# Kernel tuning notes

Hardware: AMD Instinct MI355X
Metric: run time of the kernel (lower is better)

Reference implementation:

```python
"""Two-layer hybrid decoder trunk with interleaved token mixers and adaLN conditioning.

Layer 0: adaLN-RMSNorm -> mLSTM matrix memory (chunkwise-parallel, stabilised) -> gated residual
         adaLN-RMSNorm -> squared-ReLU MLP -> gated residual
Layer 1: adaLN-RMSNorm -> Griffin recurrent block (conv4 + RG-LRU, GeLU gate branch) -> gated residual
         adaLN-RMSNorm -> squared-ReLU MLP -> gated residual
Final RMSNorm with learned gain.

Inputs:  x (BATCH, SEQ, D_MODEL) float32, c (BATCH, D_MODEL) float32, per-layer weights.
Output:  (BATCH, SEQ, D_MODEL).
"""
import jax, jax.numpy as jnp
from jax import lax

D_MODEL = 2048
BATCH = 4
SEQ = 4096
DEPTH = 2

N_MIXERS = 2
N_LAYERS_A = (DEPTH + 1) // 2
N_LAYERS_B = DEPTH // 2

H_A = 8
QK_W = D_MODEL // 2
V_W = D_MODEL
DQK = QK_W // H_A
DV = V_W // H_A
CHUNK = 128
IN_A = 2 * QK_W + 2 * V_W + 2 * H_A

D_RNN = D_MODEL
N_BLOCKS = 8
BLOCK_W = D_RNN // N_BLOCKS
CONV_W = 4
RG_C = 8.0

D_FF = 4 * D_MODEL

EPS = 1e-6


def rms_norm(x):
    xf = x.astype(jnp.float32)
    return (xf * lax.rsqrt(jnp.mean(xf * xf, axis=-1, keepdims=True) + EPS)).astype(x.dtype)


def ada_modulate(x, c, w, b):
    mod = jax.nn.silu(c) @ w + b
    shift, scale, gate = jnp.split(mod, 3, axis=-1)
    h = rms_norm(x) * (1.0 + scale[:, None, :]) + shift[:, None, :]
    return h, gate[:, None, :]


def mlstm_chunkwise(q, k, v, li, lf):
    B, H, S, _ = q.shape
    nc = S // CHUNK

    def chunks(t):
        return jnp.moveaxis(t.reshape(B, H, nc, CHUNK, *t.shape[3:]), 2, 0)

    tri = jnp.tril(jnp.ones((CHUNK, CHUNK), dtype=bool))

    def step(carry, xs):
        C, n, m = carry
        qc, kc, vc, lic, lfc = xs
        b = jnp.cumsum(lfc, axis=-1)
        d = b[..., :, None] - b[..., None, :] + lic[..., None, :]
        d = jnp.where(tri, d, -jnp.inf)
        inter = b + m[..., None]
        m_t = jnp.maximum(inter, jnp.max(d, axis=-1))
        w_inter = jnp.exp(inter - m_t)
        p = jnp.exp(d - m_t[..., None]) * jnp.einsum("bhtd,bhsd->bhts", qc, kc)
        num = (w_inter[..., None] * jnp.einsum("bhtd,bhde->bhte", qc, C)
               + jnp.einsum("bhts,bhse->bhte", p, vc))
        den = w_inter * jnp.einsum("bhtd,bhd->bht", qc, n) + jnp.sum(p, axis=-1)
        h = num / jnp.maximum(jnp.abs(den), jnp.exp(-m_t))[..., None]
        b_last = b[..., -1]
        g = b_last[..., None] - b + lic
        m_new = jnp.maximum(b_last + m, jnp.max(g, axis=-1))
        wk = jnp.exp(g - m_new[..., None])
        decay = jnp.exp(b_last + m - m_new)
        C_new = decay[..., None, None] * C + jnp.einsum("bhs,bhsd,bhse->bhde", wk, kc, vc)
        n_new = decay[..., None] * n + jnp.einsum("bhs,bhsd->bhd", wk, kc)
        return (C_new, n_new, m_new), h

    init = (jnp.zeros((B, H, DQK, DV), jnp.float32),
            jnp.zeros((B, H, DQK), jnp.float32),
            jnp.zeros((B, H), jnp.float32))
    _, hs = lax.scan(step, init, (chunks(q), chunks(k), chunks(v), chunks(li), chunks(lf)))
    return jnp.moveaxis(hs, 0, 2).reshape(B, H, S, DV)


def mlstm_mixer(h, w_in, b_gate, norm_g, w_out):
    B, S, _ = h.shape
    proj = h @ w_in
    q, k, v, o, ig, fg = jnp.split(
        proj, [QK_W, 2 * QK_W, 2 * QK_W + V_W, 2 * QK_W + 2 * V_W, 2 * QK_W + 2 * V_W + H_A], axis=-1)
    q = q.reshape(B, S, H_A, DQK).transpose(0, 2, 1, 3).astype(jnp.float32) * (DQK ** -0.5)
    k = k.reshape(B, S, H_A, DQK).transpose(0, 2, 1, 3).astype(jnp.float32)
    v = v.reshape(B, S, H_A, DV).transpose(0, 2, 1, 3).astype(jnp.float32)
    li = (ig.astype(jnp.float32) + b_gate[0].astype(jnp.float32)).transpose(0, 2, 1)
    lf = jax.nn.log_sigmoid(fg.astype(jnp.float32) + b_gate[1].astype(jnp.float32)).transpose(0, 2, 1)
    hh = mlstm_chunkwise(q, k, v, li, lf).transpose(0, 2, 1, 3)
    hh = hh * lax.rsqrt(jnp.mean(hh * hh, axis=-1, keepdims=True) + EPS)
    hh = hh.reshape(B, S, V_W) * norm_g.astype(jnp.float32)
    return (hh.astype(h.dtype) * jax.nn.sigmoid(o)) @ w_out


def _lin_combine(e1, e2):
    a1, b1 = e1
    a2, b2 = e2
    return a1 * a2, a2 * b1 + b2


def rglru_mixer(h, w_in, conv_w, conv_b, w_ra, b_ra, w_ri, b_ri, lam, w_out):
    B, S, _ = h.shape
    xb, gb = jnp.split(h @ w_in, 2, axis=-1)
    xb = lax.conv_general_dilated(
        xb, conv_w[:, None, :], window_strides=(1,), padding=[(CONV_W - 1, 0)],
        dimension_numbers=("NWC", "WIO", "NWC"), feature_group_count=D_RNN) + conv_b
    xf = xb.astype(jnp.float32)
    xblk = xf.reshape(B, S, N_BLOCKS, BLOCK_W)
    r = jax.nn.sigmoid(jnp.einsum("bsnc,ncd->bsnd", xblk, w_ra.astype(jnp.float32)).reshape(B, S, D_RNN)
                       + b_ra.astype(jnp.float32))
    i = jax.nn.sigmoid(jnp.einsum("bsnc,ncd->bsnd", xblk, w_ri.astype(jnp.float32)).reshape(B, S, D_RNN)
                       + b_ri.astype(jnp.float32))
    log_a = -RG_C * r * jax.nn.softplus(-lam.astype(jnp.float32))
    a = jnp.exp(log_a)
    u = jnp.sqrt(-jnp.expm1(2.0 * log_a)) * (i * xf)
    _, hs = lax.associative_scan(_lin_combine, (a, u), axis=1)
    y = hs.astype(h.dtype) * jax.nn.gelu(gb)
    return y @ w_out


def sq_relu_mlp(h, w1, w2):
    return jnp.square(jax.nn.relu(h @ w1)) @ w2


def setup_inputs(seed: int = 0) -> dict:
    key = jax.random.key(seed)
    ks = jax.random.split(key, 20)
    f32 = jnp.float32
    nrm = lambda k, shape, scale: jax.random.normal(k, shape, f32) * scale
    s_rg = jax.random.uniform(ks[16], (N_LAYERS_B, D_RNN), f32, 0.9, 0.999) ** (1.0 / RG_C)
    return {
        "x": nrm(ks[0], (BATCH, SEQ, D_MODEL), 1.0),
        "c": nrm(ks[1], (BATCH, D_MODEL), 1.0),
        "ada_w": nrm(ks[2], (DEPTH, 2, D_MODEL, 3 * D_MODEL), 0.5 * D_MODEL ** -0.5),
        "ada_b": nrm(ks[3], (DEPTH, 2, 3 * D_MODEL), 0.02),
        "a_w_in": nrm(ks[4], (N_LAYERS_A, D_MODEL, IN_A), D_MODEL ** -0.5),
        "a_b_gate": jnp.stack([
            nrm(ks[5], (N_LAYERS_A, H_A), 0.1),
            3.0 + 3.0 * jax.random.uniform(ks[6], (N_LAYERS_A, H_A), f32)], axis=1),
        "a_norm_g": 1.0 + nrm(ks[7], (N_LAYERS_A, V_W), 0.02),
        "a_w_out": nrm(ks[8], (N_LAYERS_A, V_W, D_MODEL), V_W ** -0.5),
        "b_w_in": nrm(ks[9], (N_LAYERS_B, D_MODEL, 2 * D_RNN), D_MODEL ** -0.5),
        "b_conv_w": nrm(ks[10], (N_LAYERS_B, CONV_W, D_RNN), CONV_W ** -0.5),
        "b_conv_b": nrm(ks[11], (N_LAYERS_B, D_RNN), 0.02),
        "b_w_ra": nrm(ks[12], (N_LAYERS_B, N_BLOCKS, BLOCK_W, BLOCK_W), BLOCK_W ** -0.5),
        "b_b_ra": nrm(ks[13], (N_LAYERS_B, D_RNN), 0.02),
        "b_w_ri": nrm(ks[14], (N_LAYERS_B, N_BLOCKS, BLOCK_W, BLOCK_W), BLOCK_W ** -0.5),
        "b_b_ri": nrm(ks[15], (N_LAYERS_B, D_RNN), 0.02),
        "b_lam": jnp.log(s_rg / (1.0 - s_rg)),
        "b_w_out": nrm(ks[17], (N_LAYERS_B, D_RNN, D_MODEL), D_RNN ** -0.5),
        "mlp_w1": nrm(ks[18], (DEPTH, D_MODEL, D_FF), D_MODEL ** -0.5),
        "mlp_w2": nrm(ks[19], (DEPTH, D_FF, D_MODEL), D_FF ** -0.5),
        "final_g": 1.0 + nrm(jax.random.fold_in(key, 99), (D_MODEL,), 0.02),
    }


def reference(x, c, ada_w, ada_b, a_w_in, a_b_gate, a_norm_g, a_w_out,
              b_w_in, b_conv_w, b_conv_b, b_w_ra, b_b_ra, b_w_ri, b_b_ri, b_lam, b_w_out,
              mlp_w1, mlp_w2, final_g):
    for layer in range(DEPTH):
        slot = layer // N_MIXERS
        h, gate = ada_modulate(x, c, ada_w[layer, 0], ada_b[layer, 0])
        if layer % N_MIXERS == 0:
            y = mlstm_mixer(h, a_w_in[slot], a_b_gate[slot], a_norm_g[slot], a_w_out[slot])
        else:
            y = rglru_mixer(h, b_w_in[slot], b_conv_w[slot], b_conv_b[slot], b_w_ra[slot], b_b_ra[slot],
                            b_w_ri[slot], b_b_ri[slot], b_lam[slot], b_w_out[slot])
        x = x + gate * y
        h, gate = ada_modulate(x, c, ada_w[layer, 1], ada_b[layer, 1])
        x = x + gate * sq_relu_mlp(h, mlp_w1[layer], mlp_w2[layer])
    return rms_norm(x) * final_g
```

## Files before the change

### kernel.hip

```cpp
#include <hip/hip_runtime.h>
#include <hip/hip_cooperative_groups.h>
#include <cstdio>
namespace cg = cooperative_groups;

#define LAS __attribute__((address_space(3)))
typedef unsigned short bf16_t;
typedef short bf16x8 __attribute__((ext_vector_type(8)));
typedef float f32x4 __attribute__((ext_vector_type(4)));
typedef float f32x2 __attribute__((ext_vector_type(2)));
typedef unsigned u32x4 __attribute__((ext_vector_type(4)));
typedef unsigned u32x2 __attribute__((ext_vector_type(2)));

constexpr int DM = 2048, NBATCH = 4, SEQ = 4096, MTOK = NBATCH * SEQ, DFF = 8192;
constexpr int NH = 8, DQK = 128, DV = 256, CH = 128, NCHUNK = SEQ / CH, INA = 6160;
constexpr int SCH = 32, SCL = SEQ / SCH;
constexpr float EPS = 1e-6f;

constexpr size_t OFF_MOD = 0;
constexpr size_t SZ_MOD = 4ull * 4 * 6144 * 4;
constexpr size_t OFF_BAR = OFF_MOD + SZ_MOD;
constexpr size_t SZ_BAR = 3456 * 4;
constexpr size_t OFF_MOD64 = OFF_BAR + 16384;
constexpr size_t SZ_MOD64 = 4ull * 4 * 6144 * 8;
constexpr size_t OFF_CNT = OFF_MOD64 + SZ_MOD64;
constexpr size_t SZ_CNT = 4ull * 64 * 256;
constexpr size_t OFF_WG16 = OFF_CNT + SZ_CNT;
constexpr size_t OFF_SCAN = OFF_WG16 + 16ull * 2048 * 2;
constexpr size_t OFF_LI = OFF_SCAN + 2ull * 4 * SCH * 2048 * 4;
constexpr size_t OFF_LF = OFF_LI + 4ull * 8 * 4096 * 4;
constexpr size_t OFF_XCH = OFF_LF + 4ull * 8 * 4096 * 4;
constexpr size_t SZ_XCH1 = 64ull * 256 * 8 * 4;
constexpr size_t OFF_W = 8ull << 20;
static_assert(OFF_XCH + 4 * SZ_XCH1 <= OFF_W, "ctl region");
constexpr size_t OFF_W_AIN = OFF_W;
constexpr size_t OFF_W_AOUT = OFF_W_AIN + 6144ull * 2048 * 2;
constexpr size_t OFF_W_BIN = OFF_W_AOUT + 2048ull * 2048 * 2;
constexpr size_t OFF_W_BOUT = OFF_W_BIN + 4096ull * 2048 * 2;
constexpr size_t OFF_W_GATE = OFF_W_BOUT + 2048ull * 2048 * 2;
constexpr size_t OFF_W_1 = OFF_W_GATE + 4096ull * 256 * 2;
constexpr size_t OFF_W_2 = OFF_W_1 + 2ull * 8192 * 2048 * 2;
constexpr size_t OFF_XR = OFF_W_2 + 2ull * 8192 * 2048 * 2;
constexpr size_t OFF_SCR = OFF_XR + (size_t)MTOK * DM * 4;
constexpr size_t SZ_ROWB = (size_t)MTOK * DM * 2;
constexpr size_t S0_HB = OFF_SCR, S0_Q = S0_HB + SZ_ROWB, S0_K = S0_Q + SZ_ROWB / 2, S0_KT = S0_K + SZ_ROWB / 2, S0_VT = S0_KT + SZ_ROWB / 2,
                 S0_O = S0_VT + SZ_ROWB, S0_HH = S0_O + SZ_ROWB, S0_END = S0_HH + 2 * SZ_ROWB, S0_AB = S0_HB;
constexpr size_t SM_U = OFF_SCR + SZ_ROWB, SM_HB = OFF_SCR + 5 * SZ_ROWB;
constexpr size_t S1_HB = OFF_SCR, S1_XB = S1_HB + SZ_ROWB, S1_GB = S1_XB + SZ_ROWB, S1_XC = S1_GB + SZ_ROWB, S1_A = S1_XC + SZ_ROWB  , S1_AB = S1_XC;
constexpr size_t WS_NEED = S0_END;

constexpr int L_XB = 148864;
constexpr int LDS_BYTES = L_XB + 64;

typedef __bf16 bf16x2_t __attribute__((ext_vector_type(2)));
__device__ __forceinline__ unsigned cvt_pk_bf16(float lo, float hi) { const bf16x2_t r = __builtin_convertvector((f32x2){lo, hi}, bf16x2_t); return __builtin_bit_cast(unsigned, r); }
__device__ __forceinline__ float bf_lo(unsigned w) { return __uint_as_float(w << 16); }
__device__ __forceinline__ float bf_hi(unsigned w) { return __uint_as_float(w & 0xffff0000u); }
__device__ __forceinline__ float wave_sum(float v) {
#pragma unroll
    for (int o = 1; o < 64; o <<= 1) v += __shfl_xor(v, o);
    return v;
}
__device__ __forceinline__ float sigmoidf_(float x) { return 1.0f / (1.0f + __expf(-x)); }
__device__ __forceinline__ int opaque_tid() { int t = threadIdx.x; asm volatile("" : "+v"(t)); return t; }
#define LDS_FENCE() asm volatile("s_waitcnt lgkmcnt(0)" ::: "memory")
#define WG_BARRIER() do { asm volatile("s_waitcnt vmcnt(0) lgkmcnt(0)" ::: "memory"); __builtin_amdgcn_s_barrier(); asm volatile("" ::: "memory"); } while (0)
#define WG_BARRIER_LDS() do { asm volatile("s_waitcnt lgkmcnt(0)" ::: "memory"); __builtin_amdgcn_s_barrier(); asm volatile("" ::: "memory"); } while (0)


#define XB_TMO      128
#define XB_XCNT(j)  (256  + 64 * (j))
#define XB_XSUB(j)  (1280 + 64 * (j))
#define XB_XGEN(j)  (2304 + 64 * (j))
#define XB_TOP      3328
#define XB_TOPGEN   3392
#define XB_SPIN_CAP (1u << 20)
__device__ __forceinline__ unsigned xb_ld(unsigned* p)              { return __hip_atomic_load(p, __ATOMIC_RELAXED, __HIP_MEMORY_SCOPE_AGENT); }
__device__ __forceinline__ unsigned xb_add(unsigned* p, unsigned v) { return __hip_atomic_fetch_add(p, v, __ATOMIC_RELAXED, __HIP_MEMORY_SCOPE_AGENT); }
__device__ __forceinline__ unsigned xb_xcc_id() { return (unsigned)__builtin_amdgcn_s_getreg((3 << 11) | 20) & 0xFu; }
#define XB_SPIN(cond, bar) do { unsigned _sp = 0; while (cond) { __builtin_amdgcn_s_sleep(1); \
    if ((++_sp & 255u) == 0u) { if (xb_ld(&(bar)[XB_TMO])) break; if (_sp > XB_SPIN_CAP) { atomicAdd(&(bar)[XB_TMO], 1u); break; } } } } while (0)
struct XcdBarrier { unsigned* bar; unsigned x; volatile LAS unsigned* st; };
__device__ __forceinline__ XcdBarrier xcd_barrier_post(unsigned* bar, volatile LAS unsigned* st) {
    XcdBarrier b; b.bar = bar; b.x = xb_xcc_id(); b.st = st;
    if (threadIdx.x == 0) (void)xb_add(&bar[XB_XCNT(b.x)], 1u);
    return b;
}
__device__ __forceinline__ void xcd_barrier_complete(unsigned* bar, unsigned x, unsigned& nloc, unsigned& nx) {
    const unsigned G = gridDim.x * gridDim.y * gridDim.z;
    unsigned sum, cnt, mine, sp = 0u;
    for (;;) {
        sum = 0u; cnt = 0u; mine = 0u;
#pragma unroll
        for (unsigned j = 0; j < 16; ++j) { const unsigned c = xb_ld(&bar[XB_XCNT(j)]); sum += c; cnt += (c > 0u) ? 1u : 0u; mine = (j == x) ? c : mine; }
        if (sum == G) break;
        __builtin_amdgcn_s_sleep(1);
        if ((++sp & 255u) == 0u) { if (xb_ld(&bar[XB_TMO])) break; if (sp > XB_SPIN_CAP) { atomicAdd(&bar[XB_TMO], 1u); break; } }
    }
    nloc = mine > 0u ? mine : 1u; nx = cnt > 0u ? cnt : 1u;
}
__device__ __forceinline__ void xcd_barrier(const XcdBarrier& b) {
    asm volatile("s_waitcnt vmcnt(0)" ::: "memory");
    __syncthreads();
    if (threadIdx.x == 0) {
        unsigned* bar = b.bar;
        __builtin_amdgcn_s_waitcnt(0);
        unsigned nloc = b.st[0], nx = b.st[1];
        if (nloc == 0u) { xcd_barrier_complete(bar, b.x, nloc, nx); b.st[0] = nloc; b.st[1] = nx; }
        const unsigned old = xb_add(&bar[XB_XSUB(b.x)], 1u);
        const unsigned gen = old / nloc;
        if (old + 1u == (gen + 1u) * nloc) {
            __builtin_amdgcn_fence(__ATOMIC_RELEASE, "agent");
            asm volatile("s_waitcnt vmcnt(0)" ::: "memory");
            const unsigned og = xb_add(&bar[XB_TOP], 1u);
            const unsigned tg = og / nx;
            if (og + 1u == (tg + 1u) * nx) xb_add(&bar[XB_TOPGEN], 1u);
            else XB_SPIN(xb_ld(&bar[XB_TOPGEN]) == tg, bar);
            __builtin_amdgcn_fence(__ATOMIC_ACQUIRE, "agent");
            xb_add(&bar[XB_XGEN(b.x)], 1u);
            asm volatile("s_waitcnt vmcnt(0)" ::: "memory");
        } else {
            XB_SPIN(xb_ld(&bar[XB_XGEN(b.x)]) == gen, bar);
            __builtin_amdgcn_fence(__ATOMIC_ACQUIRE, "agent");
            asm volatile("s_waitcnt vmcnt(0)" ::: "memory");
        }
    }
    __syncthreads();
}

struct Params {
    const float *x, *c, *ada_w, *ada_b, *a_w_in, *a_b_gate, *a_norm_g, *a_w_out, *b_w_in, *b_conv_w, *b_conv_b, *b_w_ra, *b_b_ra, *b_w_ri, *b_b_ri, *b_lam,
        *b_w_out, *mlp_w1, *mlp_w2, *final_g;
    float* out;
    unsigned char* ws;
};

constexpr int BM = 256, BK = 64, HALF = 128, HTB = HALF * BK * 2, NXCD = 8, WGM = 8;
__device__ __forceinline__ int lds_byte(int r, int c) { const int st = (r >> 4) * 2 + (c >> 5), rr = r & 15, cc = c & 31, ob = rr * 64 + cc * 2; return st * 1024 + (ob ^ (((ob >> 9) & 1) << 5)); }
__device__ __forceinline__ void stage_rc(int b, int& R, int& C) { const int st = b / 1024, sb = b % 1024, swz = sb ^ (((sb >> 9) & 1) << 5); R = (st >> 1) * 16 + swz / 64; C = (st & 1) * 32 + (swz % 64) / 2; }
__device__ __forceinline__ int perm32(int rho) { const int n = rho >> 4, i = rho & 15; return 8 * (i >> 2) + 4 * n + (i & 3); }
struct Unit { int pm, pn; };
struct StaticOrder {
    int nM, nN, nwg, G, c;
    __device__ void init(int M, int N, int G_, int c_) { nM = M / BM; nN = N / BM; nwg = nM * nN; G = G_; c = c_; }
    __device__ bool next(int i, Unit& u) const {
        const long L = (long)i * G + c; if (L >= nwg) return false;
        int wgid = (int)L; { const int q = nwg / NXCD, r = nwg % NXCD, xcd = wgid % NXCD, off = wgid / NXCD; wgid = (xcd < r ? xcd * (q + 1) : r * (q + 1) + (xcd - r) * q) + off; }
        const int nig = WGM * nN, gid = wgid / nig, fm = gid * WGM, gsz = (nM - fm) < WGM ? (nM - fm) : WGM;
        u.pm = fm + ((wgid % nig) % gsz); u.pn = (wgid % nig) / gsz; return true;
    }
};

template <class Epi>
__device__ __forceinline__ void gemm_phase(LAS unsigned char* lds, const bf16_t* A, int lda, const bf16_t* Bt, int ldb, int M, int N, int K, int asel, const Epi& E, const int fixed_round = -1) {
    const int tid = opaque_tid(), wid = __builtin_amdgcn_readfirstlane(tid >> 6), lane = tid & 63, wr = wid >> 2, wc = wid & 3, fr = lane & 15, fq = lane >> 4;
    const int nt = K / BK;
    constexpr bool NOSWAP = Epi::NOSWAP;
    StaticOrder S; S.init(M, N, gridDim.x, blockIdx.x);
    unsigned voffA[2], voffB[2];
#pragma unroll
    for (int i = 0; i < 2; ++i) { int R, C; stage_rc(tid * 16 + i * 8192, R, C); const int Rb = Epi::PERM ? ((R & ~31) + perm32(R & 31)) : R;
        voffA[i] = (unsigned)(R * lda + C) * 2u; voffB[i] = (unsigned)(Rb * ldb + C) * 2u; }
    const size_t kstep = (size_t)(BK * 2);
    const size_t hstepA = (size_t)HALF * lda * 2, hstepB = (size_t)HALF * ldb * 2;
    const size_t tstepA = 2 * hstepA, tstepB = 2 * hstepB;
    const unsigned ldsw = (unsigned)wid * 1024u;
    const int aoff = lds_byte(wr * 64 + fr, fq * 8), boff = lds_byte(wc * 32 + fr, fq * 8);
#define PG8_SA(b, h) (((b) * 2 + (h)) * HTB)
#define PG8_SB(b, h) ((4 + (b) * 2 + (h)) * HTB)
#define PG8_STAGE(bufoff, gbase, voff) do { _Pragma("unroll") for (int _i = 0; _i < 2; ++_i) \
        __builtin_amdgcn_global_load_lds((const unsigned*)((const char*)(gbase) + (voff)[_i]), (LAS unsigned*)(lds + (bufoff) + ldsw + _i * 8192), 16, 0, 0); } while (0)
#define PG8_LDA(dst, b, h) do { _Pragma("unroll") for (int m = 0; m < 4; ++m) _Pragma("unroll") for (int k = 0; k < 2; ++k) dst[m][k] = *(const LAS bf16x8*)(lds + PG8_SA(b, h) + aoff + m * 2048 + k * 1024); } while (0)
#define PG8_LDB(dst, b, h) do { _Pragma("unroll") for (int n = 0; n < 2; ++n) _Pragma("unroll") for (int k = 0; k < 2; ++k) dst[n][k] = *(const LAS bf16x8*)(lds + PG8_SB(b, h) + boff + n * 2048 + k * 1024); } while (0)
#define PG8_MMA(ai, bj, At, Bt_) do { __builtin_amdgcn_s_setprio(1); _Pragma("unroll") for (int m = 0; m < 4; ++m) _Pragma("unroll") for (int n = 0; n < 2; ++n) _Pragma("unroll") for (int k = 0; k < 2; ++k) \
        acc[ai][bj][m][n] = NOSWAP ? __builtin_amdgcn_mfma_f32_16x16x32_bf16(At[m][k], Bt_[n][k], acc[ai][bj][m][n], 0, 0, 0) : __builtin_amdgcn_mfma_f32_16x16x32_bf16(Bt_[n][k], At[m][k], acc[ai][bj][m][n], 0, 0, 0); __builtin_amdgcn_s_setprio(0); } while (0)
#define PG8_WAIT_V(n) asm volatile("s_waitcnt vmcnt(" #n ")" ::: "memory")
#define PG8_WAIT_L(n) asm volatile("s_waitcnt lgkmcnt(" #n ")" ::: "memory")
#define PG8_BAR __builtin_amdgcn_s_barrier()
#define PG8_SCHED __builtin_amdgcn_sched_barrier(0)
#define PG8_ABASE(u_) ((const char*)A + (size_t)(u_).pm * tstepA + (asel ? (size_t)((u_).pn >> 1) * 512 : (size_t)0))
    Unit cur, nxt; int ui = 0;
    if (fixed_round < 0) { if (!S.next(0, cur)) return; }
    else { const int c = blockIdx.x; cur.pm = 32 * fixed_round + 4 * (c & 7) + (c >> 6); cur.pn = (c >> 3) & 7; }
    f32x4 acc[2][2][4][2];
#pragma unroll
    for (int a = 0; a < 2; ++a)
#pragma unroll
        for (int b = 0; b < 2; ++b)
#pragma unroll
            for (int m = 0; m < 4; ++m)
#pragma unroll
                for (int n = 0; n < 2; ++n) acc[a][b][m][n] = (f32x4){0.f, 0.f, 0.f, 0.f};
    bf16x8 At[4][2], B0[2][2], B1[2][2];
    const char* cA = PG8_ABASE(cur); const char* cB = (const char*)Bt + (size_t)cur.pn * tstepB;
    PG8_STAGE(PG8_SB(0, 0), cB, voffB); PG8_STAGE(PG8_SA(0, 0), cA, voffA); PG8_STAGE(PG8_SB(0, 1), cB + hstepB, voffB); PG8_STAGE(PG8_SA(0, 1), cA + hstepA, voffA);
    if (wr == 1) PG8_BAR;
    PG8_WAIT_V(4); PG8_BAR;
    PG8_STAGE(PG8_SB(1, 0), cB + kstep, voffB); PG8_STAGE(PG8_SA(1, 0), cA + kstep, voffA); PG8_STAGE(PG8_SB(1, 1), cB + hstepB + kstep, voffB);
    PG8_WAIT_V(6); PG8_BAR;
    for (;;) {
        const bool has_next = (fixed_round < 0) && S.next(ui + 1, nxt);
        const char* nA = has_next ? PG8_ABASE(nxt) : cA; const char* nB = has_next ? (const char*)Bt + (size_t)nxt.pn * tstepB : cB;
        for (int t = 0; t < nt; t += 2) {
            const bool last = (t == nt - 2);
            const char* a1 = cA + (size_t)(t + 1) * kstep;
            const char* a2 = last ? nA : cA + (size_t)(t + 2) * kstep; const char* b2 = last ? nB : cB + (size_t)(t + 2) * kstep;
            const char* a3 = a2 + kstep; const char* b3 = b2 + kstep;
            PG8_LDB(B0, 0, 0); PG8_SCHED; PG8_LDA(At, 0, 0); PG8_STAGE(PG8_SA(1, 1), a1 + hstepA, voffA);
            PG8_WAIT_L(8); PG8_BAR; PG8_WAIT_L(0); PG8_MMA(0, 0, At, B0); PG8_BAR; PG8_SCHED;
            PG8_LDB(B1, 0, 1); PG8_STAGE(PG8_SB(0, 0), b2, voffB);
            PG8_BAR; PG8_WAIT_L(0); PG8_MMA(0, 1, At, B1); PG8_BAR;
            PG8_LDA(At, 0, 1); PG8_STAGE(PG8_SA(0, 0), a2, voffA);
            PG8_BAR; PG8_WAIT_L(0); PG8_MMA(1, 0, At, B0); PG8_BAR; PG8_SCHED;
            PG8_STAGE(PG8_SB(0, 1), b2 + hstepB, voffB);
            PG8_WAIT_V(6); PG8_BAR; PG8_MMA(1, 1, At, B1); PG8_BAR;
            PG8_LDB(B0, 1, 0); PG8_SCHED; PG8_LDA(At, 1, 0); PG8_STAGE(PG8_SA(0, 1), a2 + hstepA, voffA);
            PG8_WAIT_L(8); PG8_BAR; PG8_WAIT_L(0); PG8_MMA(0, 0, At, B0); PG8_BAR; PG8_SCHED;
            PG8_LDB(B1, 1, 1); PG8_STAGE(PG8_SB(1, 0), b3, voffB);
            PG8_BAR; PG8_WAIT_L(0); PG8_MMA(0, 1, At, B1); PG8_BAR;
            PG8_LDA(At, 1, 1); PG8_STAGE(PG8_SA(1, 0), a3, voffA);
            PG8_BAR; PG8_WAIT_L(0); PG8_MMA(1, 0, At, B0); PG8_BAR; PG8_SCHED;
            PG8_STAGE(PG8_SB(1, 1), b3 + hstepB, voffB);
            PG8_WAIT_V(6); PG8_BAR; PG8_MMA(1, 1, At, B1); PG8_BAR;
        }
        if constexpr (!Epi::AFTER_DRAIN) E(acc, cur, wr, wc, fr, fq);
        if (!has_next) break;
#pragma unroll
        for (int a = 0; a < 2; ++a)
#pragma unroll
            for (int b = 0; b < 2; ++b)
#pragma unroll
                for (int m = 0; m < 4; ++m)
#pragma unroll
                    for (int n = 0; n < 2; ++n) acc[a][b][m][n] = (f32x4){0.f, 0.f, 0.f, 0.f};
        cur = nxt; cA = nA; cB = nB; ++ui;
    }
    PG8_WAIT_V(0);
    if (wr == 0) PG8_BAR;
    PG8_BAR;
    if constexpr (Epi::AFTER_DRAIN) E.fused(acc, cur, wr, wc, fr, fq, lds);
#undef PG8_SA
#undef PG8_SB
#undef PG8_STAGE
#undef PG8_LDA
#undef PG8_LDB
#undef PG8_MMA
#undef PG8_WAIT_V
#undef PG8_WAIT_L
#undef PG8_BAR
#undef PG8_SCHED
#undef PG8_ABASE
}

typedef f32x4 AccT[2][2][4][2];

template <bool IN_F32>
struct EpiResid {
    static constexpr bool PERM = true, NOSWAP = false, AFTER_DRAIN = false;
    const void* Xin; bf16_t* Xout; const float* gate;
    __device__ __forceinline__ void operator()(const AccT& acc, const Unit& u, int wr, int wc, int fr, int fq) const {
        const int row0 = u.pm * BM + wr * 64 + fr, col0 = u.pn * BM + wc * 32 + 8 * fq;
        const float* g = gate + (u.pm >> 4) * 6144 + col0;
        f32x4 gv[2][2];
#pragma unroll
        for (int bj = 0; bj < 2; ++bj)
#pragma unroll
            for (int n = 0; n < 2; ++n) gv[bj][n] = *(const f32x4*)(g + bj * HALF + n * 4);
#pragma unroll
        for (int ai = 0; ai < 2; ++ai) {
            f32x4 xin[4][2][2];
#pragma unroll
            for (int m = 0; m < 4; ++m) { const size_t off = (size_t)(row0 + ai * HALF + m * 16) * DM + col0;
#pragma unroll
                for (int bj = 0; bj < 2; ++bj) {
                    if (IN_F32) { xin[m][bj][0] = *(const f32x4*)((const float*)Xin + off + bj * HALF); xin[m][bj][1] = *(const f32x4*)((const float*)Xin + off + bj * HALF + 4); }
                    else { const u32x4 w = *(const u32x4*)((const bf16_t*)Xin + off + bj * HALF);
                        xin[m][bj][0] = (f32x4){bf_lo(w.x), bf_hi(w.x), bf_lo(w.y), bf_hi(w.y)}; xin[m][bj][1] = (f32x4){bf_lo(w.z), bf_hi(w.z), bf_lo(w.w), bf_hi(w.w)}; } } }
            asm volatile("" ::: "memory");
#pragma unroll
            for (int m = 0; m < 4; ++m) { const size_t off = (size_t)(row0 + ai * HALF + m * 16) * DM + col0;
#pragma unroll
                for (int bj = 0; bj < 2; ++bj) { const f32x4 v0 = xin[m][bj][0] + gv[bj][0] * acc[ai][bj][m][0], v1 = xin[m][bj][1] + gv[bj][1] * acc[ai][bj][m][1];
                    u32x4 w; w.x = cvt_pk_bf16(v0[0], v0[1]); w.y = cvt_pk_bf16(v0[2], v0[3]); w.z = cvt_pk_bf16(v1[0], v1[1]); w.w = cvt_pk_bf16(v1[2], v1[3]);
                    *(u32x4*)(Xout + off + bj * HALF) = w; } }
            asm volatile("" ::: "memory");
        }
    }
};
template <bool IN_F32, bool FINAL>
struct EpiResidNorm {
    static constexpr bool PERM = true, NOSWAP = false, AFTER_DRAIN = true;
    const void* Xin; bf16_t* Xout; const float* gate; const float* modn; bf16_t* H; const float* fg; float* OUT; unsigned* X; unsigned* cnt;
    __device__ __forceinline__ void fused(AccT& acc, const Unit& u, int wr, int wc, int fr, int fq, LAS unsigned char* lds) const {
        const int tid = opaque_tid(), wid = tid >> 6, lane = tid & 63;
        const int row0 = u.pm * BM + wr * 64 + fr, col0 = u.pn * BM + wc * 32 + 8 * fq, bb = u.pm >> 4;
        LAS float* P = (LAS float*)lds; LAS float* Ssh = (LAS float*)(lds + 8192);
        {
            const float* g = gate + bb * 6144 + col0;
            f32x4 gv[2][2];
#pragma unroll
            for (int bj = 0; bj < 2; ++bj)
#pragma unroll
                for (int n = 0; n < 2; ++n) gv[bj][n] = *(const f32x4*)(g + bj * HALF + n * 4);
#pragma unroll
            for (int ai = 0; ai < 2; ++ai) {
                f32x4 xin[4][2][2];
#pragma unroll
                for (int m = 0; m < 4; ++m) { const size_t off = (size_t)(row0 + ai * HALF + m * 16) * DM + col0;
#pragma unroll
                    for (int bj = 0; bj < 2; ++bj) {
                        if (IN_F32) { xin[m][bj][0] = *(const f32x4*)((const float*)Xin + off + bj * HALF); xin[m][bj][1] = *(const f32x4*)((const float*)Xin + off + bj * HALF + 4); }
                        else { const u32x4 w = *(const u32x4*)((const bf16_t*)Xin + off + bj * HALF);
                            xin[m][bj][0] = (f32x4){bf_lo(w.x), bf_hi(w.x), bf_lo(w.y), bf_hi(w.y)}; xin[m][bj][1] = (f32x4){bf_lo(w.z), bf_hi(w.z), bf_lo(w.w), bf_hi(w.w)}; } } }
                asm volatile("" ::: "memory");
#pragma unroll
                for (int m = 0; m < 4; ++m) { const size_t off = (size_t)(row0 + ai * HALF + m * 16) * DM + col0;
#pragma unroll
                    for (int bj = 0; bj < 2; ++bj) { const f32x4 v0 = xin[m][bj][0] + gv[bj][0] * acc[ai][bj][m][0], v1 = xin[m][bj][1] + gv[bj][1] * acc[ai][bj][m][1];
                        u32x4 w; w.x = cvt_pk_bf16(v0[0], v0[1]); w.y = cvt_pk_bf16(v0[2], v0[3]); w.z = cvt_pk_bf16(v1[0], v1[1]); w.w = cvt_pk_bf16(v1[2], v1[3]);
                        if (!FINAL) *(u32x4*)(Xout + off + bj * HALF) = w;
                        acc[ai][bj][m][0] = (f32x4){bf_lo(w.x), bf_hi(w.x), bf_lo(w.y), bf_hi(w.y)}; acc[ai][bj][m][1] = (f32x4){bf_lo(w.z), bf_hi(w.z), bf_lo(w.w), bf_hi(w.w)}; } }
                asm volatile("" ::: "memory");
            }
        }
#pragma unroll
        for (int ai = 0; ai < 2; ++ai)
#pragma unroll
            for (int m = 0; m < 4; ++m) { float sq = 0.f;
#pragma unroll
                for (int bj = 0; bj < 2; ++bj)
#pragma unroll
                    for (int n = 0; n < 2; ++n) { const f32x4 x = acc[ai][bj][m][n]; sq += (x[0] * x[0] + x[1] * x[1]) + (x[2] * x[2] + x[3] * x[3]); }
                sq += __shfl_xor(sq, 16); sq += __shfl_xor(sq, 32);
                if (fq == 0) P[(ai * HALF + wr * 64 + m * 16 + fr) * 4 + wc] = sq; }
        WG_BARRIER_LDS();
        if (tid < 256) { const float t = (P[tid * 4] + P[tid * 4 + 1]) + (P[tid * 4 + 2] + P[tid * 4 + 3]);
            __hip_atomic_store(X + ((size_t)u.pm * 256 + tid) * 8 + u.pn, __float_as_uint(t), __ATOMIC_RELAXED, __HIP_MEMORY_SCOPE_AGENT); }
        asm volatile("s_waitcnt vmcnt(0)" ::: "memory");
        if (tid < 256 && lane == 0) __hip_atomic_fetch_add(cnt + 64 * u.pm, 1u, __ATOMIC_RELAXED, __HIP_MEMORY_SCOPE_AGENT);
        if (wid == 0) { unsigned spins = 0;
            while ((unsigned)__builtin_amdgcn_readfirstlane((int)__hip_atomic_load(cnt + 64 * u.pm, __ATOMIC_RELAXED, __HIP_MEMORY_SCOPE_AGENT)) < 32u) { __builtin_amdgcn_s_sleep(1); if (++spins > (1u << 22)) break; }
            __builtin_amdgcn_fence(__ATOMIC_ACQUIRE, "agent");
            asm volatile("s_waitcnt vmcnt(0)" ::: "memory"); }
        WG_BARRIER();
        if (tid < 256) { const unsigned* xp = X + ((size_t)u.pm * 256 + tid) * 8; float t = 0.f;
#pragma unroll
            for (int q = 0; q < 8; ++q) t += __uint_as_float(__hip_atomic_load(xp + q, __ATOMIC_RELAXED, __HIP_MEMORY_SCOPE_AGENT));
            Ssh[tid] = rsqrtf(t * (1.0f / DM) + EPS); }
        WG_BARRIER();
        f32x4 c0[2][2], c1[2][2];
#pragma unroll
        for (int bj = 0; bj < 2; ++bj)
#pragma unroll
            for (int n = 0; n < 2; ++n) { const int col = col0 + bj * HALF + n * 4;
                if (FINAL) { c0[bj][n] = *(const f32x4*)(fg + col); c1[bj][n] = (f32x4){0.f, 0.f, 0.f, 0.f}; }
                else { c0[bj][n] = *(const f32x4*)(modn + bb * 6144 + DM + col) + 1.0f; c1[bj][n] = *(const f32x4*)(modn + bb * 6144 + col); } }
#pragma unroll
        for (int ai = 0; ai < 2; ++ai)
#pragma unroll
            for (int m = 0; m < 4; ++m) { const int rl = ai * HALF + wr * 64 + m * 16 + fr; const float rstd = Ssh[rl]; const size_t off = (size_t)(row0 + ai * HALF + m * 16) * DM + col0;
#pragma unroll
                for (int bj = 0; bj < 2; ++bj) { const f32x4 o0 = acc[ai][bj][m][0] * rstd * c0[bj][0] + c1[bj][0], o1 = acc[ai][bj][m][1] * rstd * c0[bj][1] + c1[bj][1];
                    if (FINAL) { *(f32x4*)(OUT + off + bj * HALF) = o0; *(f32x4*)(OUT + off + bj * HALF + 4) = o1; }
                    else { u32x4 w; w.x = cvt_pk_bf16(o0[0], o0[1]); w.y = cvt_pk_bf16(o0[2], o0[3]); w.z = cvt_pk_bf16(o1[0], o1[1]); w.w = cvt_pk_bf16(o1[2], o1[3]);
                        *(u32x4*)(H + off + bj * HALF) = w; } } }
        WG_BARRIER_LDS();
    }
};
struct EpiSqRelu {
    static constexpr bool PERM = true, NOSWAP = false, AFTER_DRAIN = false;
    bf16_t* O;
    __device__ __forceinline__ void operator()(const AccT& acc, const Unit& u, int wr, int wc, int fr, int fq) const {
        const int row0 = u.pm * BM + wr * 64 + fr, col0 = u.pn * BM + wc * 32 + 8 * fq;
#pragma unroll
        for (int ai = 0; ai < 2; ++ai)
#pragma unroll
            for (int m = 0; m < 4; ++m) { bf16_t* rowp = O + (size_t)(row0 + ai * HALF + m * 16) * DFF + col0;
#pragma unroll
                for (int bj = 0; bj < 2; ++bj) { f32x4 v0 = acc[ai][bj][m][0], v1 = acc[ai][bj][m][1];
#pragma unroll
                    for (int j = 0; j < 4; ++j) { float a = fmaxf(v0[j], 0.f), b = fmaxf(v1[j], 0.f); v0[j] = a * a; v1[j] = b * b; }
                    u32x4 w; w.x = cvt_pk_bf16(v0[0], v0[1]); w.y = cvt_pk_bf16(v0[2], v0[3]); w.z = cvt_pk_bf16(v1[0], v1[1]); w.w = cvt_pk_bf16(v1[2], v1[3]);
                    *(u32x4*)(rowp + bj * HALF) = w; } }
    }
};
struct EpiProj {
    static constexpr bool PERM = true, NOSWAP = false, AFTER_DRAIN = false;
    bf16_t *Q, *Kn, *KT, *VT, *O; int pn_off;
    __device__ __forceinline__ void operator()(const AccT& acc, const Unit& u, int wr, int wc, int fr, int fq) const {
        const int row0 = u.pm * BM + wr * 64 + fr;
        const int pn = u.pn + pn_off;
        const int cl = wc * 32 + 8 * fq;
        if (pn < 8) {
            bf16_t* base = pn < 4 ? Q : Kn; const int colt = (pn & 3) * BM; const float sc = pn < 4 ? 0.08838834764831845f : 1.0f;
#pragma unroll
            for (int ai = 0; ai < 2; ++ai)
#pragma unroll
                for (int m = 0; m < 4; ++m) { bf16_t* rowp = base + (size_t)(row0 + ai * HALF + m * 16) * 1024 + colt + cl;
#pragma unroll
                    for (int bj = 0; bj < 2; ++bj) { const f32x4 v0 = acc[ai][bj][m][0] * sc, v1 = acc[ai][bj][m][1] * sc;
                        u32x4 w; w.x = cvt_pk_bf16(v0[0], v0[1]); w.y = cvt_pk_bf16(v0[2], v0[3]); w.z = cvt_pk_bf16(v1[0], v1[1]); w.w = cvt_pk_bf16(v1[2], v1[3]);
                        *(u32x4*)(rowp + bj * HALF) = w; } }
        }
        if (pn >= 16) {
            const int colt = (pn - 16) * BM;
#pragma unroll
            for (int ai = 0; ai < 2; ++ai)
#pragma unroll
                for (int m = 0; m < 4; ++m) { bf16_t* rowp = O + (size_t)(row0 + ai * HALF + m * 16) * DM + colt + cl;
#pragma unroll
                    for (int bj = 0; bj < 2; ++bj) { const f32x4 v0 = acc[ai][bj][m][0], v1 = acc[ai][bj][m][1];
                        u32x4 w; w.x = cvt_pk_bf16(v0[0], v0[1]); w.y = cvt_pk_bf16(v0[2], v0[3]); w.z = cvt_pk_bf16(v1[0], v1[1]); w.w = cvt_pk_bf16(v1[2], v1[3]);
                        *(u32x4*)(rowp + bj * HALF) = w; } }
        }
        if (pn >= 4 && pn < 16) {
            const bool isk = pn < 8;
            bf16_t* base = isk ? KT : VT;
            const int feat0 = (isk ? (pn - 4) : (pn - 8)) * BM;
            const int bb = u.pm >> 4; const int s0 = (u.pm & 15) * BM + wr * 64 + fr;
            const size_t bbase = (size_t)bb * (isk ? 1024 : 2048);
#pragma unroll
            for (int ai = 0; ai < 2; ++ai)
#pragma unroll
                for (int m = 0; m < 4; ++m) { const int s = s0 + ai * HALF + m * 16;
#pragma unroll
                    for (int bj = 0; bj < 2; ++bj)
#pragma unroll
                        for (int n = 0; n < 2; ++n)
#pragma unroll
                            for (int j = 0; j < 4; ++j) { const int feat = feat0 + bj * HALF + cl + 4 * n + j;
                                const unsigned w = cvt_pk_bf16(acc[ai][bj][m][n][j], 0.f);
                                base[(bbase + feat) * SEQ + s] = (bf16_t)(w & 0xffffu); } }
        }
    }
};
struct EpiVT {
    static constexpr bool PERM = false, NOSWAP = true, AFTER_DRAIN = false;
    bf16_t* VT;
    __device__ __forceinline__ void operator()(const AccT& acc, const Unit& u, int wr, int wc, int fr, int fq) const {
        const int bb = u.pm >> 4, s0 = (u.pm & 15) * BM + wr * 64 + 4 * fq, feat0 = u.pn * BM + wc * 32 + fr;
#pragma unroll
        for (int bj = 0; bj < 2; ++bj)
#pragma unroll
            for (int n = 0; n < 2; ++n) { bf16_t* fp = VT + ((size_t)bb * 2048 + feat0 + bj * HALF + n * 16) * SEQ + s0;
#pragma unroll
                for (int ai = 0; ai < 2; ++ai)
#pragma unroll
                    for (int m = 0; m < 4; ++m) { const f32x4 v = acc[ai][bj][m][n]; u32x2 w; w.x = cvt_pk_bf16(v[0], v[1]); w.y = cvt_pk_bf16(v[2], v[3]);
                        *(u32x2*)(fp + ai * HALF + m * 16) = w; } }
    }
};
struct EpiRgIn {
    static constexpr bool PERM = true, NOSWAP = false, AFTER_DRAIN = false;
    bf16_t *XB, *GB;
    __device__ __forceinline__ void operator()(const AccT& acc, const Unit& u, int wr, int wc, int fr, int fq) const {
        const int row0 = u.pm * BM + wr * 64 + fr; const bool isg = u.pn >= 8;
        bf16_t* base = isg ? GB : XB; const int col0 = (u.pn & 7) * BM + wc * 32 + 8 * fq;
#pragma unroll
        for (int ai = 0; ai < 2; ++ai)
#pragma unroll
            for (int m = 0; m < 4; ++m) { bf16_t* rowp = base + (size_t)(row0 + ai * HALF + m * 16) * DM + col0;
#pragma unroll
                for (int bj = 0; bj < 2; ++bj) { f32x4 v0 = acc[ai][bj][m][0], v1 = acc[ai][bj][m][1];
                    if (isg) {
#pragma unroll
                        for (int j = 0; j < 4; ++j) { float a = v0[j], b = v1[j];
                            const float ta = 1.5957691216057308f * (a + 0.044715f * a * a * a), tb = 1.5957691216057308f * (b + 0.044715f * b * b * b);
                            v0[j] = a * __builtin_amdgcn_rcpf(1.0f + __expf(-ta)); v1[j] = b * __builtin_amdgcn_rcpf(1.0f + __expf(-tb)); } }
                    u32x4 w; w.x = cvt_pk_bf16(v0[0], v0[1]); w.y = cvt_pk_bf16(v0[2], v0[3]); w.z = cvt_pk_bf16(v1[0], v1[1]); w.w = cvt_pk_bf16(v1[2], v1[3]);
                    *(u32x4*)(rowp + bj * HALF) = w; } }
    }
};
struct EpiGate {
    static constexpr bool PERM = false, NOSWAP = false, AFTER_DRAIN = false;
    const bf16_t* XC; const float *b_ra, *b_ri, *lam; unsigned* AU;
    __device__ __forceinline__ void operator()(const AccT& acc, const Unit& u, int wr, int wc, int fr, int fq) const {
        const int row0 = u.pm * BM + wr * 64 + fr, ch0 = u.pn * HALF + wc * 32 + 4 * fq;
#pragma unroll
        for (int n = 0; n < 2; ++n) {
            u32x2 xw[2][4];
#pragma unroll
            for (int ai = 0; ai < 2; ++ai)
#pragma unroll
                for (int m = 0; m < 4; ++m) xw[ai][m] = *(const u32x2*)(XC + (size_t)(row0 + ai * HALF + m * 16) * DM + ch0 + 16 * n);
            const f32x4 bra = *(const f32x4*)(b_ra + ch0 + 16 * n), bri = *(const f32x4*)(b_ri + ch0 + 16 * n), l = *(const f32x4*)(lam + ch0 + 16 * n);
            f32x4 sp;
#pragma unroll
            for (int j = 0; j < 4; ++j) sp[j] = -8.0f * log1pf(__expf(-l[j]));
#pragma unroll
            for (int ai = 0; ai < 2; ++ai)
#pragma unroll
                for (int m = 0; m < 4; ++m) { const size_t off = (size_t)(row0 + ai * HALF + m * 16) * DM + ch0 + 16 * n;
                    const f32x4 rp = acc[ai][0][m][n] + bra, ip = acc[ai][1][m][n] + bri;
                    const u32x2 w = xw[ai][m]; const float xv[4] = {bf_lo(w.x), bf_hi(w.x), bf_lo(w.y), bf_hi(w.y)};
                    u32x4 o;
#pragma unroll
                    for (int j = 0; j < 4; ++j) { const float r = __builtin_amdgcn_rcpf(1.0f + __expf(-rp[j])), ig = __builtin_amdgcn_rcpf(1.0f + __expf(-ip[j])); const float la = sp[j] * r; const float d = 1.0f - __expf(la);
                        o[j] = cvt_pk_bf16(d, __builtin_amdgcn_sqrtf(fmaxf(d * (2.0f - d), 0.f)) * (ig * xv[j])); }
                    *(u32x4*)(AU + off) = o; }
        }
    }
};

__device__ __forceinline__ void transpose_item(const float* src, int ldsrc, bf16_t* dst, int lddst, int kt, int ntile, LAS float* scr, int lane) {
    const int k0 = kt * 64, n0 = ntile * 64, l16 = lane & 15, l4 = lane >> 4;
    f32x4 tv[16];
#pragma unroll
    for (int i = 0; i < 16; ++i) tv[i] = *(const f32x4*)(src + (size_t)(k0 + l4 + 4 * i) * ldsrc + n0 + 4 * l16);
#pragma unroll
    for (int i = 0; i < 16; ++i) { const int kk = l4 + 4 * i; const f32x4 v = tv[i];
        LAS float* d = scr + kk * 65 + 4 * l16; d[0] = v[0]; d[1] = v[1]; d[2] = v[2]; d[3] = v[3]; }
    LDS_FENCE();
    const int c = lane & 7;
#pragma unroll
    for (int j = 0; j < 8; ++j) { const int n = (lane >> 3) + 8 * j; const LAS float* s = scr + (8 * c) * 65 + n;
        u32x4 o; o.x = cvt_pk_bf16(s[0], s[65]); o.y = cvt_pk_bf16(s[2 * 65], s[3 * 65]); o.z = cvt_pk_bf16(s[4 * 65], s[5 * 65]); o.w = cvt_pk_bf16(s[6 * 65], s[7 * 65]);
        *(u32x4*)(dst + (size_t)(n0 + n) * lddst + k0 + 8 * c) = o; }
    LDS_FENCE();
}
__device__ __forceinline__ void gemv_item(const Params& p, unsigned long long* MOD, int it, LAS float* scr, int lane) {
    const int mat = it / 1536, rem = it % 1536, cb = rem >> 6, ks = rem & 63, k0 = ks * 32, n0 = cb * 256 + 4 * lane;
#pragma unroll
    for (int i = 0; i < 2; ++i) { const int idx = lane + 64 * i, b = idx >> 5, kk = idx & 31; const float cv = p.c[b * DM + k0 + kk]; scr[idx] = cv / (1.0f + __expf(-cv)); }
    LDS_FENCE();
    const float* W = p.ada_w + (size_t)mat * DM * 6144 + (size_t)k0 * 6144 + n0;
    f32x4 a0 = {0, 0, 0, 0}, a1 = a0, a2 = a0, a3 = a0;
#pragma unroll 16
    for (int kk = 0; kk < 32; ++kk) { const f32x4 w = *(const f32x4*)(W + (size_t)kk * 6144);
        a0 += w * scr[kk]; a1 += w * scr[32 + kk]; a2 += w * scr[64 + kk]; a3 += w * scr[96 + kk]; }
    if (ks == 0) { const f32x4 bv = *(const f32x4*)(p.ada_b + mat * 6144 + n0); a0 += bv; a1 += bv; a2 += bv; a3 += bv; }
    unsigned long long* o = MOD + (size_t)mat * 4 * 6144 + n0;
#pragma unroll
    for (int j = 0; j < 4; ++j) { atomicAdd(o + j, (unsigned long long)__float2ll_rn(a0[j] * 1099511627776.0f)); atomicAdd(o + 6144 + j, (unsigned long long)__float2ll_rn(a1[j] * 1099511627776.0f));
        atomicAdd(o + 2 * 6144 + j, (unsigned long long)__float2ll_rn(a2[j] * 1099511627776.0f)); atomicAdd(o + 3 * 6144 + j, (unsigned long long)__float2ll_rn(a3[j] * 1099511627776.0f)); }
    LDS_FENCE();
}
__device__ __forceinline__ void phase0(const Params& p, LAS unsigned char* lds, const bool do_gemv = true) {
    const int tid = opaque_tid(), lane = tid & 63, wave = __builtin_amdgcn_readfirstlane(tid >> 6);
    const int G = gridDim.x, gw = blockIdx.x * 8 + wave, NGW = G * 8;
    LAS float* scr = (LAS float*)(lds + wave * 16640);
    unsigned char* ws = p.ws;
    { bf16_t* WG16 = (bf16_t*)(ws + OFF_WG16);
      for (int idx = blockIdx.x * 512 + tid; idx < 16 * 2048; idx += G * 512) { const int g = idx & 15, k = idx >> 4;
          const unsigned w = cvt_pk_bf16(p.a_w_in[(size_t)k * INA + 6144 + g], 0.f); WG16[g * 2048 + k] = (bf16_t)(w & 0xffffu); } }
    constexpr int I_GEMV = 6144, I_AIN = 32 * 96, I_SQ = 32 * 32, I_BIN = 32 * 64, I_MLP = 32 * 128, I_GATE = 256;
    constexpr int NITEMS = I_GEMV + I_AIN + 2 * I_SQ + I_BIN + 4 * I_MLP + I_GATE;
    unsigned long long* MOD = (unsigned long long*)(ws + OFF_MOD64);
    for (int it = gw; it < NITEMS; it += NGW) {
        int r = it;
        if (r < I_GEMV) { if (do_gemv) gemv_item(p, MOD, r, scr, lane); continue; } r -= I_GEMV;
        if (r < I_AIN) { transpose_item(p.a_w_in, INA, (bf16_t*)(ws + OFF_W_AIN), 2048, r / 96, r % 96, scr, lane); continue; } r -= I_AIN;
        if (r < I_SQ) { transpose_item(p.a_w_out, 2048, (bf16_t*)(ws + OFF_W_AOUT), 2048, r / 32, r % 32, scr, lane); continue; } r -= I_SQ;
        if (r < I_SQ) { transpose_item(p.b_w_out, 2048, (bf16_t*)(ws + OFF_W_BOUT), 2048, r / 32, r % 32, scr, lane); continue; } r -= I_SQ;
        if (r < I_BIN) { transpose_item(p.b_w_in, 4096, (bf16_t*)(ws + OFF_W_BIN), 2048, r / 64, r % 64, scr, lane); continue; } r -= I_BIN;
        if (r < 2 * I_MLP) { const int l = r / I_MLP, q = r % I_MLP; transpose_item(p.mlp_w1 + (size_t)l * DM * DFF, DFF, (bf16_t*)(ws + OFF_W_1) + (size_t)l * DFF * DM, DM, q / 128, q % 128, scr, lane); continue; } r -= 2 * I_MLP;
        if (r < 2 * I_MLP) { const int l = r / I_MLP, q = r % I_MLP; transpose_item(p.mlp_w2 + (size_t)l * DM * DFF, DM, (bf16_t*)(ws + OFF_W_2) + (size_t)l * DFF * DM, DFF, q / 32, q % 32, scr, lane); continue; } r -= 2 * I_MLP;
        { const int sub = r >> 3, q = r & 7, kt = q >> 1, ntile = q & 1, nb = sub >> 2, gate = (sub >> 1) & 1, dh = sub & 1;
          const float* src = (gate ? p.b_w_ri : p.b_w_ra) + (size_t)nb * 65536 + dh * 128;
          bf16_t* dst = (bf16_t*)(ws + OFF_W_GATE) + (size_t)((nb * 2 + dh) * 256 + gate * 128) * 256;
          transpose_item(src, 256, dst, 256, kt, ntile, scr, lane); }
    }
}

__device__ __forceinline__ f32x4 ld_fx4(const unsigned long long* p) {
    const long long a = (long long)p[0], b = (long long)p[1], c = (long long)p[2], d = (long long)p[3];
    return (f32x4){(float)a, (float)b, (float)c, (float)d} * 9.094947017729282e-13f;
}
template <bool FINAL>
__device__ __forceinline__ void norm_phase(const float* X, const float* mod, bf16_t* H, const float* fg, float* OUT, const unsigned long long* acc64 = nullptr, float* modf = nullptr) {
    const int tid = opaque_tid(), lane = tid & 63, wave = tid >> 6;
    const int gw = blockIdx.x * 8 + wave, NGW = gridDim.x * 8;
    if (acc64) for (int i = blockIdx.x * 512 + tid; i < 4 * 4 * 6144; i += gridDim.x * 512) modf[i] = (float)(long long)acc64[i] * 9.094947017729282e-13f;
    for (int r = gw; r < MTOK; r += NGW) {
        const f32x4* xr = (const f32x4*)(X + (size_t)r * DM) + lane;
        f32x4 v[8]; float ss = 0.f;
#pragma unroll
        for (int j = 0; j < 8; ++j) { v[j] = xr[64 * j]; ss += (v[j][0] * v[j][0] + v[j][1] * v[j][1]) + (v[j][2] * v[j][2] + v[j][3] * v[j][3]); }
        const float rstd = rsqrtf(wave_sum(ss) * (1.0f / DM) + EPS);
        if (FINAL) {
#pragma unroll
            for (int j = 0; j < 8; ++j) { const f32x4 g = *((const f32x4*)fg + lane + 64 * j); *((f32x4*)(OUT + (size_t)r * DM) + lane + 64 * j) = v[j] * rstd * g; }
        } else {
            const float* mb = mod + (r >> 12) * 6144; const unsigned long long* mb64 = acc64 + (r >> 12) * 6144;
#pragma unroll
            for (int j = 0; j < 8; ++j) { const f32x4 sh = acc64 ? ld_fx4(mb64 + 4 * (lane + 64 * j)) : *((const f32x4*)mb + lane + 64 * j), sc = acc64 ? ld_fx4(mb64 + DM + 4 * (lane + 64 * j)) : *((const f32x4*)(mb + DM) + lane + 64 * j);
                const f32x4 o = v[j] * rstd * (sc + 1.0f) + sh; u32x2 w; w.x = cvt_pk_bf16(o[0], o[1]); w.y = cvt_pk_bf16(o[2], o[3]);
                *((u32x2*)(H + (size_t)r * DM) + lane + 64 * j) = w; }
        }
    }
}
template <bool FINAL>
__device__ __forceinline__ void norm_phase_b(const bf16_t* X, const float* mod, bf16_t* H, const float* fg, float* OUT) {
    const int tid = opaque_tid(), lane = tid & 63, wave = tid >> 6;
    const int gw = blockIdx.x * 8 + wave, NGW = gridDim.x * 8;
    for (int rb = gw; rb < MTOK / 2; rb += NGW) {
        u32x4 raw[2][4];
#pragma unroll
        for (int q = 0; q < 2; ++q)
#pragma unroll
            for (int j = 0; j < 4; ++j) raw[q][j] = *((const u32x4*)(X + (size_t)(2 * rb + q) * DM) + lane + 64 * j);
#pragma unroll
        for (int q = 0; q < 2; ++q) {
            const int r = 2 * rb + q;
            f32x4 v[4][2]; float ss = 0.f;
#pragma unroll
            for (int j = 0; j < 4; ++j) { const u32x4 w = raw[q][j];
                v[j][0] = (f32x4){bf_lo(w.x), bf_hi(w.x), bf_lo(w.y), bf_hi(w.y)}; v[j][1] = (f32x4){bf_lo(w.z), bf_hi(w.z), bf_lo(w.w), bf_hi(w.w)};
#pragma unroll
                for (int h = 0; h < 2; ++h) ss += (v[j][h][0] * v[j][h][0] + v[j][h][1] * v[j][h][1]) + (v[j][h][2] * v[j][h][2] + v[j][h][3] * v[j][h][3]); }
            const float rstd = rsqrtf(wave_sum(ss) * (1.0f / DM) + EPS);
            if (FINAL) {
#pragma unroll
                for (int j = 0; j < 4; ++j)
#pragma unroll
                    for (int h = 0; h < 2; ++h) { const int col = 8 * lane + 512 * j + 4 * h; const f32x4 g = *(const f32x4*)(fg + col); *(f32x4*)(OUT + (size_t)r * DM + col) = v[j][h] * rstd * g; }
            } else {
                const float* mb = mod + (r >> 12) * 6144;
#pragma unroll
                for (int j = 0; j < 4; ++j) { f32x4 o[2];
#pragma unroll
                    for (int h = 0; h < 2; ++h) { const int col = 8 * lane + 512 * j + 4 * h; const f32x4 sh = *(const f32x4*)(mb + col), sc = *(const f32x4*)(mb + DM + col); o[h] = v[j][h] * rstd * (sc + 1.0f) + sh; }
                    u32x4 w; w.x = cvt_pk_bf16(o[0][0], o[0][1]); w.y = cvt_pk_bf16(o[0][2], o[0][3]); w.z = cvt_pk_bf16(o[1][0], o[1][1]); w.w = cvt_pk_bf16(o[1][2], o[1][3]);
                    *((u32x4*)(H + (size_t)r * DM) + lane + 64 * j) = w; }
            }
        }
    }
}
__device__ __forceinline__ void headnorm_phase(const bf16_t* HH, const bf16_t* O, const float* ng, bf16_t* AB) {
    const int tid = opaque_tid(), lane = tid & 63, wave = tid >> 6;
    const int gw = blockIdx.x * 8 + wave, NGW = gridDim.x * 8;
    for (int r = gw; r < MTOK; r += NGW) {
        const u32x4* xr = (const u32x4*)(HH + (size_t)r * DM) + lane; const u32x4* orow = (const u32x4*)(O + (size_t)r * DM) + lane;
        u32x4 hv[4], ov[4];
#pragma unroll
        for (int j = 0; j < 4; ++j) { hv[j] = xr[64 * j]; ov[j] = orow[64 * j]; }
#pragma unroll
        for (int j = 0; j < 4; ++j) {
            const f32x4 v0 = {bf_lo(hv[j].x), bf_hi(hv[j].x), bf_lo(hv[j].y), bf_hi(hv[j].y)}, v1 = {bf_lo(hv[j].z), bf_hi(hv[j].z), bf_lo(hv[j].w), bf_hi(hv[j].w)};
            float ss = (v0[0] * v0[0] + v0[1] * v0[1]) + (v0[2] * v0[2] + v0[3] * v0[3]) + (v1[0] * v1[0] + v1[1] * v1[1]) + (v1[2] * v1[2] + v1[3] * v1[3]);
#pragma unroll
            for (int o = 1; o < 32; o <<= 1) ss += __shfl_xor(ss, o);
            const float rs = rsqrtf(ss * (1.0f / DV) + EPS);
            const int col = 8 * lane + 512 * j; const f32x4 g0 = *(const f32x4*)(ng + col), g1 = *(const f32x4*)(ng + col + 4);
            const f32x4 o0 = {bf_lo(ov[j].x), bf_hi(ov[j].x), bf_lo(ov[j].y), bf_hi(ov[j].y)}, o1 = {bf_lo(ov[j].z), bf_hi(ov[j].z), bf_lo(ov[j].w), bf_hi(ov[j].w)};
            f32x4 r0, r1;
#pragma unroll
            for (int q = 0; q < 4; ++q) { r0[q] = v0[q] * rs * g0[q] * sigmoidf_(o0[q]); r1[q] = v1[q] * rs * g1[q] * sigmoidf_(o1[q]); }
            u32x4 w; w.x = cvt_pk_bf16(r0[0], r0[1]); w.y = cvt_pk_bf16(r0[2], r0[3]); w.z = cvt_pk_bf16(r1[0], r1[1]); w.w = cvt_pk_bf16(r1[2], r1[3]);
            *((u32x4*)(AB + (size_t)r * DM) + lane + 64 * j) = w; }
    }
}

__device__ __forceinline__ float log_sigmoidf_(float x) { return fminf(x, 0.f) - log1pf(__expf(-fabsf(x))); }
__device__ __forceinline__ void gates_phase(const bf16_t* HB, const bf16_t* WG16, const float* bg, float* LI, float* LF) {
    const int tid = opaque_tid(), lane = tid & 63, wave = tid >> 6, fr = lane & 15, fq = lane >> 4;
    for (int rt = wave * gridDim.x + blockIdx.x; rt < MTOK / 16; rt += 8 * gridDim.x) {
        const bf16_t* ap = HB + (size_t)(rt * 16 + fr) * DM + 8 * fq; const bf16_t* bp = WG16 + fr * DM + 8 * fq;
        f32x4 acc = {0.f, 0.f, 0.f, 0.f};
#pragma unroll 16
        for (int kk = 0; kk < 64; ++kk) { const bf16x8 a = *(const bf16x8*)(ap + 32 * kk), b = *(const bf16x8*)(bp + 32 * kk);
            acc = __builtin_amdgcn_mfma_f32_16x16x32_bf16(a, b, acc, 0, 0, 0); }
        const int r0 = rt * 16 + 4 * fq, bb = r0 >> 12, s = r0 & 4095, g = fr & 7;
        const float bias = bg[fr];
        f32x4 o;
        if (fr < 8) { o = acc + bias; *(f32x4*)(LI + (size_t)(bb * 8 + g) * SEQ + s) = o; }
        else {
#pragma unroll
            for (int j = 0; j < 4; ++j) o[j] = log_sigmoidf_(acc[j] + bias);
            *(f32x4*)(LF + (size_t)(bb * 8 + g) * SEQ + s) = o; }
    }
}

constexpr int RS = 272;
constexpr int L_Q = 0, L_K = 34816, L_KT = 69632, L_VT = 104448, L_CT = 117504  , L_SC = 143616  ;
constexpr int SC_FLOATS = 656;
__device__ __forceinline__ void mlstm_phase(LAS unsigned char* lds, const bf16_t* Q, const bf16_t* Kn, const bf16_t* KT, const bf16_t* VT, const float* LI, const float* LF, bf16_t* HH) {
    const int tid = opaque_tid(), lane = tid & 63, w = __builtin_amdgcn_readfirstlane(tid >> 6), fr = lane & 15, fq = lane >> 4;
    for (int item = blockIdx.x; item < NBATCH * NH * 8; item += gridDim.x) {
        const int xcd = item & 7, slot = item >> 3, eb = slot & 7, bh = xcd * 4 + (slot >> 3), hh = bh & 7, bb = bh >> 3;
        WG_BARRIER();
        for (int i = tid; i < 2 * 13056 / 4; i += 512) *(LAS unsigned*)(lds + L_CT + 4 * i) = 0u;
        for (int i = tid; i < 16 * RS / 4; i += 512) *(LAS unsigned*)(lds + L_VT + 32 * RS + 4 * i) = (i < RS / 4) ? 0x3F803F80u : 0u;
        const bf16_t* gQ = Q + (size_t)bb * SEQ * 1024 + hh * 128;
        const bf16_t* gK = Kn + (size_t)bb * SEQ * 1024 + hh * 128;
        const bf16_t* gKT = KT + (size_t)(bb * 8 + hh) * 128 * SEQ;
        const bf16_t* gVT = VT + ((size_t)(bb * 8 + hh) * 256 + eb * 32) * SEQ;
        const float* gLI = LI + (size_t)(bb * 8 + hh) * SEQ; const float* gLF = LF + (size_t)(bb * 8 + hh) * SEQ;
        bf16_t* gH = HH + (size_t)bb * SEQ * DM + hh * 256 + eb * 32;
        u32x4 rq[4], rk[4], rkt[4], rvt; f32x2 rli = {0.f, 0.f}, rlf = {0.f, 0.f};
        const int prow = tid >> 4, pseg = tid & 15;
        float m_prev = 0.f;
#define ML_LOAD(c_) do { const int s0_ = (c_) * CH; \
            _Pragma("unroll") for (int i = 0; i < 4; ++i) { const int row = prow + 32 * i; \
                rq[i] = *(const u32x4*)(gQ + (size_t)(s0_ + row) * 1024 + pseg * 8); rk[i] = *(const u32x4*)(gK + (size_t)(s0_ + row) * 1024 + pseg * 8); \
                rkt[i] = *(const u32x4*)(gKT + (size_t)row * SEQ + s0_ + pseg * 8); } \
            rvt = *(const u32x4*)(gVT + (size_t)prow * SEQ + s0_ + pseg * 8); } while (0)
#define ML_LOADG(c_) do { rli = *(const f32x2*)(gLI + (c_) * CH + 2 * lane); rlf = *(const f32x2*)(gLF + (c_) * CH + 2 * lane); } while (0)
#define ML_SCALARS(sb_) do { LAS float* sA_ = (LAS float*)(lds + L_SC + (sb_) * (SC_FLOATS * 4)); \
            const float c1 = rlf[0] + rlf[1]; float incl = c1; \
            _Pragma("unroll") for (int o = 1; o < 64; o <<= 1) { const float t = __shfl_up(incl, o); if (lane >= o) incl += t; } \
            const float b1 = incl, b0 = incl - rlf[1]; const float a0 = rli[0] - b0, a1 = rli[1] - b1; float im = fmaxf(a0, a1); \
            _Pragma("unroll") for (int o = 1; o < 64; o <<= 1) { const float t = __shfl_up(im, o); if (lane >= o) im = fmaxf(im, t); } \
            float ex = __shfl_up(im, 1); if (lane == 0) ex = -INFINITY; \
            const float mx0 = fmaxf(m_prev, fmaxf(ex, a0)), mx1 = fmaxf(m_prev, im); const float mxl = __shfl(mx1, 63), bl = __shfl(b1, 63); \
            *(LAS f32x2*)(sA_ + 2 * lane) = (f32x2){a0, a1}; *(LAS f32x2*)(sA_ + 128 + 2 * lane) = (f32x2){mx0, mx1}; *(LAS f32x2*)(sA_ + 256 + 2 * lane) = (f32x2){b0, b1}; \
            *(LAS f32x2*)(sA_ + 384 + 2 * lane) = (f32x2){__expf(a0 - mxl), __expf(a1 - mxl)}; \
            if (lane == 0) { sA_[512] = m_prev; sA_[513] = mxl; sA_[514] = __expf(m_prev - mxl); } \
            m_prev = bl + mxl; } while (0)
        ML_LOAD(0);
        if (w == 0) { ML_LOADG(0); ML_SCALARS(0); ML_LOADG(1); }
        f32x4 accC[2][3];
#pragma unroll
        for (int dd = 0; dd < 2; ++dd)
#pragma unroll
            for (int e3 = 0; e3 < 3; ++e3) accC[dd][e3] = (f32x4){0.f, 0.f, 0.f, 0.f};
        for (int c = 0; c < NCHUNK; ++c) {
            const int sb = c & 1;
            LAS float* sA = (LAS float*)(lds + L_SC + sb * (SC_FLOATS * 4)); LAS float* sMx = sA + 128; LAS float* sB = sA + 256; LAS float* sWk = sA + 384; LAS float* sMisc = sA + 512;
            WG_BARRIER();
            {
                const f32x4 wk0 = *(const LAS f32x4*)(sWk + pseg * 8), wk1 = *(const LAS f32x4*)(sWk + pseg * 8 + 4);
#pragma unroll
                for (int i = 0; i < 4; ++i) { const int row = prow + 32 * i;
                    *(LAS u32x4*)(lds + L_Q + row * RS + pseg * 16) = rq[i]; *(LAS u32x4*)(lds + L_K + row * RS + pseg * 16) = rk[i];
                    const u32x4 v = rkt[i]; u32x4 o;
                    o.x = cvt_pk_bf16(bf_lo(v.x) * wk0[0], bf_hi(v.x) * wk0[1]); o.y = cvt_pk_bf16(bf_lo(v.y) * wk0[2], bf_hi(v.y) * wk0[3]);
                    o.z = cvt_pk_bf16(bf_lo(v.z) * wk1[0], bf_hi(v.z) * wk1[1]); o.w = cvt_pk_bf16(bf_lo(v.w) * wk1[2], bf_hi(v.w) * wk1[3]);
                    *(LAS u32x4*)(lds + L_KT + row * RS + pseg * 16) = o; }
                *(LAS u32x4*)(lds + L_VT + prow * RS + pseg * 16) = rvt;
            }
            WG_BARRIER_LDS();
            if (c + 1 < NCHUNK) ML_LOAD(c + 1);
            if (w == 0 && c + 1 < NCHUNK) { ML_SCALARS(sb ^ 1); if (c + 2 < NCHUNK) ML_LOADG(c + 2); }
            bf16x8 qf[4];
#pragma unroll
            for (int kk = 0; kk < 4; ++kk) qf[kk] = *(const LAS bf16x8*)(lds + L_Q + (16 * w + fr) * RS + (32 * kk + 8 * fq) * 2);
            f32x4 acc2[3] = {{0.f, 0.f, 0.f, 0.f}, {0.f, 0.f, 0.f, 0.f}, {0.f, 0.f, 0.f, 0.f}};
            const int ctb = L_CT + sb * 13056;
#pragma unroll
            for (int kk = 0; kk < 4; ++kk)
#pragma unroll
                for (int e3 = 0; e3 < 3; ++e3) { const bf16x8 cf = *(const LAS bf16x8*)(lds + ctb + (16 * e3 + fr) * RS + (32 * kk + 8 * fq) * 2);
                    acc2[e3] = __builtin_amdgcn_mfma_f32_16x16x32_bf16(qf[kk], cf, acc2[e3], 0, 0, 0); }
            const float mp = sMisc[0];
            const f32x4 mx4 = *(const LAS f32x4*)(sMx + 16 * w + 4 * fq), b4 = *(const LAS f32x4*)(sB + 16 * w + 4 * fq);
            {
                f32x4 wi;
#pragma unroll
                for (int j = 0; j < 4; ++j) wi[j] = __expf(mp - mx4[j]);
#pragma unroll
                for (int e3 = 0; e3 < 3; ++e3) acc2[e3] *= wi;
            }
            const int tl = 16 * w + fr; const float mxt = sMx[tl];
#pragma unroll
            for (int kk = 0; kk < 4; ++kk) {
                if (2 * kk <= w) {
                    unsigned pw[4] = {0u, 0u, 0u, 0u};
#pragma unroll
                    for (int h = 0; h < 2; ++h) { const int i = 2 * kk + h;
                        if (i <= w) { f32x4 sacc = {0.f, 0.f, 0.f, 0.f};
#pragma unroll
                            for (int k2 = 0; k2 < 4; ++k2) { const bf16x8 kf = *(const LAS bf16x8*)(lds + L_K + (16 * i + fr) * RS + (32 * k2 + 8 * fq) * 2);
                                sacc = __builtin_amdgcn_mfma_f32_16x16x32_bf16(kf, qf[k2], sacc, 0, 0, 0); }
                            const f32x4 av = *(const LAS f32x4*)(sA + 16 * i + 4 * fq); float pv[4];
#pragma unroll
                            for (int j = 0; j < 4; ++j) { const int sidx = 16 * i + 4 * fq + j; pv[j] = (sidx <= tl) ? sacc[j] * __expf(av[j] - mxt) : 0.f; }
                            pw[2 * h] = cvt_pk_bf16(pv[0], pv[1]); pw[2 * h + 1] = cvt_pk_bf16(pv[2], pv[3]); } }
                    const bf16x8 pf = __builtin_bit_cast(bf16x8, (u32x4){pw[0], pw[1], pw[2], pw[3]});
#pragma unroll
                    for (int e3 = 0; e3 < 3; ++e3) { const LAS unsigned char* vp = lds + L_VT + (16 * e3 + fr) * RS + (32 * kk + 4 * fq) * 2;
                        const u32x2 v0 = *(const LAS u32x2*)vp, v1 = *(const LAS u32x2*)(vp + 32);
                        const bf16x8 vf = __builtin_bit_cast(bf16x8, (u32x4){v0.x, v0.y, v1.x, v1.y});
                        acc2[e3] = __builtin_amdgcn_mfma_f32_16x16x32_bf16(pf, vf, acc2[e3], 0, 0, 0); }
                }
            }
            {
                const int s0 = c * CH;
#pragma unroll
                for (int j = 0; j < 4; ++j) { const float den = __shfl(acc2[2][j], lane & 48); const float thr = __expf(-(b4[j] + mx4[j]));
                    const float inv = 1.0f / fmaxf(fabsf(den), thr); bf16_t* hp = gH + (size_t)(s0 + 16 * w + 4 * fq + j) * DM + fr;
                    const unsigned hw = cvt_pk_bf16(acc2[0][j] * inv, acc2[1][j] * inv); hp[0] = (bf16_t)(hw & 0xffffu); hp[16] = (bf16_t)(hw >> 16); }
            }
            if (w < 4) {
                const float decay = sMisc[2];
                const int ctn = L_CT + (sb ^ 1) * 13056;
                bf16x8 vf[4][3];
#pragma unroll
                for (int kk = 0; kk < 4; ++kk)
#pragma unroll
                    for (int e3 = 0; e3 < 3; ++e3) vf[kk][e3] = *(const LAS bf16x8*)(lds + L_VT + (16 * e3 + fr) * RS + (32 * kk + 8 * fq) * 2);
#pragma unroll
                for (int dd = 0; dd < 2; ++dd) { const int dt = w + 4 * dd;
#pragma unroll
                    for (int e3 = 0; e3 < 3; ++e3) accC[dd][e3] *= decay;
#pragma unroll
                    for (int kk = 0; kk < 4; ++kk) { const bf16x8 kf = *(const LAS bf16x8*)(lds + L_KT + (16 * dt + fr) * RS + (32 * kk + 8 * fq) * 2);
#pragma unroll
                        for (int e3 = 0; e3 < 3; ++e3) accC[dd][e3] = __builtin_amdgcn_mfma_f32_16x16x32_bf16(kf, vf[kk][e3], accC[dd][e3], 0, 0, 0); }
#pragma unroll
                    for (int e3 = 0; e3 < 3; ++e3) { u32x2 o; o.x = cvt_pk_bf16(accC[dd][e3][0], accC[dd][e3][1]); o.y = cvt_pk_bf16(accC[dd][e3][2], accC[dd][e3][3]);
                        *(LAS u32x2*)(lds + ctn + (16 * e3 + fr) * RS + (16 * dt + 4 * fq) * 2) = o; } }
            }
        }
#undef ML_LOAD
#undef ML_LOADG
#undef ML_SCALARS
    }
    WG_BARRIER();
}

__device__ __forceinline__ void conv_item(const bf16_t* XB, const float* cw, const float* cb, bf16_t* XC, int idx) {
    const int r = idx >> 8, ch = (idx & 255) * 8, t = r & (SEQ - 1);
    u32x4 xv[4];
#pragma unroll
    for (int wv = 0; wv < 4; ++wv) { const int tt = t - 3 + wv; xv[wv] = (tt >= 0) ? *(const u32x4*)(XB + (size_t)(r - 3 + wv) * DM + ch) : (u32x4){0u, 0u, 0u, 0u}; }
    float acc[8];
    { const f32x4 b0 = *(const f32x4*)(cb + ch), b1 = *(const f32x4*)(cb + ch + 4);
#pragma unroll
      for (int j = 0; j < 4; ++j) { acc[j] = b0[j]; acc[4 + j] = b1[j]; } }
#pragma unroll
    for (int wv = 0; wv < 4; ++wv) { const f32x4 w0 = *(const f32x4*)(cw + wv * DM + ch), w1 = *(const f32x4*)(cw + wv * DM + ch + 4); const u32x4 x = xv[wv];
        acc[0] += w0[0] * bf_lo(x.x); acc[1] += w0[1] * bf_hi(x.x); acc[2] += w0[2] * bf_lo(x.y); acc[3] += w0[3] * bf_hi(x.y);
        acc[4] += w1[0] * bf_lo(x.z); acc[5] += w1[1] * bf_hi(x.z); acc[6] += w1[2] * bf_lo(x.w); acc[7] += w1[3] * bf_hi(x.w); }
    u32x4 o; o.x = cvt_pk_bf16(acc[0], acc[1]); o.y = cvt_pk_bf16(acc[2], acc[3]); o.z = cvt_pk_bf16(acc[4], acc[5]); o.w = cvt_pk_bf16(acc[6], acc[7]);
    *(u32x4*)(XC + (size_t)r * DM + ch) = o;
}
__device__ __forceinline__ void conv_own_tiles(const bf16_t* XB, const float* cw, const float* cb, bf16_t* XC) {
    const int tid = opaque_tid(), cg = tid & 31, rb = tid >> 5;
    StaticOrder S; S.init(MTOK, 4096, gridDim.x, blockIdx.x);
    for (int i = 0; ; ++i) {
        Unit u; if (!S.next(i, u)) break;
        if (u.pn >= 8) continue;
        const int ch = u.pn * 256 + cg * 8; const size_t row0 = (size_t)u.pm * 256 + rb * 16;
        f32x4 w0[4], w1[4];
#pragma unroll
        for (int wv = 0; wv < 4; ++wv) { w0[wv] = *(const f32x4*)(cw + wv * DM + ch); w1[wv] = *(const f32x4*)(cw + wv * DM + ch + 4); }
        const f32x4 b0 = *(const f32x4*)(cb + ch), b1 = *(const f32x4*)(cb + ch + 4);
        u32x4 xr[19];
#pragma unroll
        for (int k = 0; k < 19; ++k) xr[k] = (rb == 0 && k < 3) ? (u32x4){0u, 0u, 0u, 0u} : *(const u32x4*)(XB + (row0 + k - 3) * DM + ch);
#pragma unroll
        for (int r = 0; r < 16; ++r) {
            if (rb == 0 && r < 3) continue;
            f32x4 a0 = b0, a1 = b1;
#pragma unroll
            for (int wv = 0; wv < 4; ++wv) { const u32x4 x = xr[r + wv];
                a0 += w0[wv] * (f32x4){bf_lo(x.x), bf_hi(x.x), bf_lo(x.y), bf_hi(x.y)}; a1 += w1[wv] * (f32x4){bf_lo(x.z), bf_hi(x.z), bf_lo(x.w), bf_hi(x.w)}; }
            u32x4 o; o.x = cvt_pk_bf16(a0[0], a0[1]); o.y = cvt_pk_bf16(a0[2], a0[3]); o.z = cvt_pk_bf16(a1[0], a1[1]); o.w = cvt_pk_bf16(a1[2], a1[3]);
            *(u32x4*)(XC + (row0 + r) * DM + ch) = o; }
    }
}
__device__ __forceinline__ void conv_halo_rows(const bf16_t* XB, const float* cw, const float* cb, bf16_t* XC) {
    const int tid = opaque_tid();
    StaticOrder S; S.init(MTOK, 4096, gridDim.x, blockIdx.x);
    for (int i0 = 0; ; i0 += 4) {
        Unit u; if (!S.next(i0, u)) break;
        const int ui = i0 + tid / 96, rem = tid % 96;
        if (tid < 384 && S.next(ui, u)) { const int r = u.pm * 256 + (rem >> 5); conv_item(XB, cw, cb, XC, r * 256 + (u.pn >> 1) * 32 + (rem & 31)); }
    }
    asm volatile("s_waitcnt vmcnt(0)" ::: "memory");
    __syncthreads();
}
__device__ __forceinline__ void conv_phase(const bf16_t* XB, const float* cw, const float* cb, bf16_t* XC) {
    const int G = gridDim.x, rows_per = (MTOK + G - 1) / G, r0 = blockIdx.x * rows_per, r1 = min(MTOK, r0 + rows_per);
    const int tid = opaque_tid();
#pragma unroll 4
    for (int idx = r0 * 256 + tid; idx < r1 * 256; idx += 512) conv_item(XB, cw, cb, XC, idx);
}
__device__ __forceinline__ void scan1_phase(const unsigned* AU, float* PA, float* PH) {
    const int nth = gridDim.x * 512;
    for (int idx = blockIdx.x * 512 + opaque_tid(); idx < NBATCH * SCH * 1024; idx += nth) {
        const int ch = (idx & 1023) * 2, cc = (idx >> 10) & (SCH - 1), bb = idx >> 15;
        const size_t base = (size_t)(bb * SEQ + cc * SCL) * DM + ch;
        float h0 = 0.f, h1 = 0.f, p0 = 1.f, p1 = 1.f;
#pragma unroll 16
        for (int t = 0; t < SCL; ++t) { const u32x2 w = *(const u32x2*)(AU + base + (size_t)t * DM);
            const float a0 = 1.0f - bf_lo(w.x), a1 = 1.0f - bf_lo(w.y);
            h0 = a0 * h0 + bf_hi(w.x); h1 = a1 * h1 + bf_hi(w.y); p0 *= a0; p1 *= a1; }
        const size_t o = (size_t)(bb * SCH + cc) * DM + ch;
        *(f32x2*)(PA + o) = (f32x2){p0, p1}; *(f32x2*)(PH + o) = (f32x2){h0, h1};
    }
}
__device__ __forceinline__ void scan1_own_tiles(const unsigned* AU, float* PA, float* PH) {
    const int tid = opaque_tid();
    StaticOrder S; S.init(MTOK, 4096, gridDim.x, blockIdx.x);
    for (int i0 = 0; ; i0 += 4) {
        Unit u; const int ui = i0 + (tid >> 7);
        if (!S.next(i0, u)) break;
        if (S.next(ui, u)) {
            const int half = (tid >> 6) & 1, pair = tid & 63, ch = u.pn * 128 + 2 * pair;
            const int bb = u.pm >> 4, cc = (u.pm & 15) * 2 + half;
            const size_t base = (size_t)(u.pm * 256 + half * SCL) * DM + ch;
            float h0 = 0.f, h1 = 0.f, p0 = 1.f, p1 = 1.f;
#pragma unroll 16
            for (int t = 0; t < SCL; ++t) { const u32x2 w = *(const u32x2*)(AU + base + (size_t)t * DM);
                const float a0 = 1.0f - bf_lo(w.x), a1 = 1.0f - bf_lo(w.y);
                h0 = a0 * h0 + bf_hi(w.x); h1 = a1 * h1 + bf_hi(w.y); p0 *= a0; p1 *= a1; }
            const size_t o = (size_t)(bb * SCH + cc) * DM + ch;
            *(f32x2*)(PA + o) = (f32x2){p0, p1}; *(f32x2*)(PH + o) = (f32x2){h0, h1};
        }
    }
}
__device__ __forceinline__ void scan2_phase(const unsigned* AU, const float* PA, const float* PH, const bf16_t* GB, bf16_t* AB) {
    const int nth = gridDim.x * 512;
    for (int idx = blockIdx.x * 512 + opaque_tid(); idx < NBATCH * SCH * 1024; idx += nth) {
        const int ch = (idx & 1023) * 2, cc = (idx >> 10) & (SCH - 1), bb = idx >> 15;
        float h0 = 0.f, h1 = 0.f;
        for (int q = 0; q < cc; ++q) { const size_t o = (size_t)(bb * SCH + q) * DM + ch; const f32x2 pa = *(const f32x2*)(PA + o), ph = *(const f32x2*)(PH + o);
            h0 = pa[0] * h0 + ph[0]; h1 = pa[1] * h1 + ph[1]; }
        const size_t base = (size_t)(bb * SEQ + cc * SCL) * DM + ch;
#pragma unroll 16
        for (int t = 0; t < SCL; ++t) { const u32x2 w = *(const u32x2*)(AU + base + (size_t)t * DM);
            const unsigned g = *(const unsigned*)(GB + base + (size_t)t * DM);
            h0 = (1.0f - bf_lo(w.x)) * h0 + bf_hi(w.x); h1 = (1.0f - bf_lo(w.y)) * h1 + bf_hi(w.y);
            *(unsigned*)(AB + base + (size_t)t * DM) = cvt_pk_bf16(h0 * bf_lo(g), h1 * bf_hi(g)); }
    }
}

__device__ __forceinline__ void mlp_block(const Params& p, LAS unsigned char* lds, const XcdBarrier& xb, const int layer) {
    unsigned char* ws = p.ws;
    bf16_t* XR = (bf16_t*)(ws + OFF_XR);
    const float* MODp = (const float*)(ws + OFF_MOD);
    const float* mod = MODp + (layer * 2 + 1) * 4 * 6144;
    { EpiSqRelu e{(bf16_t*)(ws + SM_U)};
      gemm_phase(lds, (const bf16_t*)(ws + SM_HB), DM, (const bf16_t*)(ws + OFF_W_1) + (size_t)layer * DFF * DM, DM, MTOK, DFF, DM, 0, e); }
    xcd_barrier(xb);
    const bf16_t* A = (const bf16_t*)(ws + SM_U); const bf16_t* B = (const bf16_t*)(ws + OFF_W_2) + (size_t)layer * DFF * DM;
    unsigned* X = (unsigned*)(ws + OFF_XCH + (size_t)(layer == 0 ? 1 : 3) * SZ_XCH1); unsigned* cnt = (unsigned*)(ws + OFF_CNT) + (layer == 0 ? 1 : 3) * 64 * 64;
    if (layer == 0) {
        EpiResidNorm<false, false> e{XR, XR, mod + 4096, MODp + 2 * 4 * 6144, (bf16_t*)(ws + S1_HB), nullptr, nullptr, X, cnt};
        gemm_phase(lds, A, DFF, B, DFF, MTOK, DM, DFF, 0, e, 0);
        gemm_phase(lds, A, DFF, B, DFF, MTOK, DM, DFF, 0, e, 1);
        xcd_barrier(xb);
    } else {
        EpiResidNorm<false, true> e{XR, nullptr, mod + 4096, nullptr, nullptr, p.final_g, p.out, X, cnt};
        gemm_phase(lds, A, DFF, B, DFF, MTOK, DM, DFF, 0, e, 0);
        gemm_phase(lds, A, DFF, B, DFF, MTOK, DM, DFF, 0, e, 1);
    }
}
__global__ void __launch_bounds__(512) mega_fwd(Params p) {
    extern __shared__ __attribute__((aligned(16))) unsigned char smem[];
    LAS unsigned char* lds = (LAS unsigned char*)smem;
    unsigned char* ws = p.ws;
    if (ws == nullptr) cg::this_grid().sync();
    volatile LAS unsigned* xst = (volatile LAS unsigned*)(lds + L_XB);
    if (threadIdx.x < 4) xst[threadIdx.x] = 0u;
    __syncthreads();
    const XcdBarrier xb = xcd_barrier_post((unsigned*)(ws + OFF_BAR), xst);
    float* MOD = (float*)(ws + OFF_MOD);
    bf16_t* XR = (bf16_t*)(ws + OFF_XR);

    phase0(p, lds);
    xcd_barrier(xb);
    norm_phase<false>(p.x, MOD + 0 * 4 * 6144, (bf16_t*)(ws + S0_HB), nullptr, nullptr, (const unsigned long long*)(ws + OFF_MOD64), MOD);
    xcd_barrier(xb);
    gates_phase((const bf16_t*)(ws + S0_HB), (const bf16_t*)(ws + OFF_WG16), p.a_b_gate, (float*)(ws + OFF_LI), (float*)(ws + OFF_LF));
    { EpiProj e{(bf16_t*)(ws + S0_Q), (bf16_t*)(ws + S0_K), (bf16_t*)(ws + S0_KT), (bf16_t*)(ws + S0_VT), (bf16_t*)(ws + S0_O), 0};
      gemm_phase(lds, (const bf16_t*)(ws + S0_HB), DM, (const bf16_t*)(ws + OFF_W_AIN), DM, MTOK, 2048, DM, 0, e); }
    { EpiVT e{(bf16_t*)(ws + S0_VT)};
      gemm_phase(lds, (const bf16_t*)(ws + S0_HB), DM, (const bf16_t*)(ws + OFF_W_AIN) + (size_t)2048 * DM, DM, MTOK, 2048, DM, 0, e); }
    { EpiProj e{(bf16_t*)(ws + S0_Q), (bf16_t*)(ws + S0_K), (bf16_t*)(ws + S0_KT), (bf16_t*)(ws + S0_VT), (bf16_t*)(ws + S0_O), 16};
      gemm_phase(lds, (const bf16_t*)(ws + S0_HB), DM, (const bf16_t*)(ws + OFF_W_AIN) + (size_t)4096 * DM, DM, MTOK, 2048, DM, 0, e); }
    xcd_barrier(xb);
    mlstm_phase(lds, (const bf16_t*)(ws + S0_Q), (const bf16_t*)(ws + S0_K), (const bf16_t*)(ws + S0_KT), (const bf16_t*)(ws + S0_VT), (const float*)(ws + OFF_LI), (const float*)(ws + OFF_LF), (bf16_t*)(ws + S0_HH));
    xcd_barrier(xb);
    headnorm_phase((const bf16_t*)(ws + S0_HH), (const bf16_t*)(ws + S0_O), p.a_norm_g, (bf16_t*)(ws + S0_AB));
    xcd_barrier(xb);
    { EpiResidNorm<true, false> e{p.x, XR, MOD + 0 * 4 * 6144 + 4096, MOD + 1 * 4 * 6144, (bf16_t*)(ws + SM_HB), nullptr, nullptr, (unsigned*)(ws + OFF_XCH), (unsigned*)(ws + OFF_CNT)};
      gemm_phase(lds, (const bf16_t*)(ws + S0_AB), DM, (const bf16_t*)(ws + OFF_W_AOUT), DM, MTOK, DM, DM, 0, e, 0);
      gemm_phase(lds, (const bf16_t*)(ws + S0_AB), DM, (const bf16_t*)(ws + OFF_W_AOUT), DM, MTOK, DM, DM, 0, e, 1); }
    xcd_barrier(xb);
    mlp_block(p, lds, xb, 0);
    { EpiRgIn e{(bf16_t*)(ws + S1_XB), (bf16_t*)(ws + S1_GB)};
      gemm_phase(lds, (const bf16_t*)(ws + S1_HB), DM, (const bf16_t*)(ws + OFF_W_BIN), DM, MTOK, 4096, DM, 0, e); }
    conv_own_tiles((const bf16_t*)(ws + S1_XB), p.b_conv_w, p.b_conv_b, (bf16_t*)(ws + S1_XC));
    xcd_barrier(xb);
    conv_halo_rows((const bf16_t*)(ws + S1_XB), p.b_conv_w, p.b_conv_b, (bf16_t*)(ws + S1_XC));
    { EpiGate e{(const bf16_t*)(ws + S1_XC), p.b_b_ra, p.b_b_ri, p.b_lam, (unsigned*)(ws + S1_A)};
      gemm_phase(lds, (const bf16_t*)(ws + S1_XC), DM, (const bf16_t*)(ws + OFF_W_GATE), 256, MTOK, 4096, 256, 1, e); }
    scan1_own_tiles((const unsigned*)(ws + S1_A), (float*)(ws + OFF_SCAN), (float*)(ws + OFF_SCAN) + NBATCH * SCH * DM);
    xcd_barrier(xb);
    scan2_phase((const unsigned*)(ws + S1_A), (const float*)(ws + OFF_SCAN), (const float*)(ws + OFF_SCAN) + NBATCH * SCH * DM, (const bf16_t*)(ws + S1_GB), (bf16_t*)(ws + S1_AB));
    xcd_barrier(xb);
    { EpiResidNorm<false, false> e{XR, XR, MOD + 2 * 4 * 6144 + 4096, MOD + 3 * 4 * 6144, (bf16_t*)(ws + SM_HB), nullptr, nullptr, (unsigned*)(ws + OFF_XCH + 2 * SZ_XCH1), (unsigned*)(ws + OFF_CNT) + 2 * 64 * 64};
      gemm_phase(lds, (const bf16_t*)(ws + S1_AB), DM, (const bf16_t*)(ws + OFF_W_BOUT), DM, MTOK, DM, DM, 0, e, 0);
      gemm_phase(lds, (const bf16_t*)(ws + S1_AB), DM, (const bf16_t*)(ws + OFF_W_BOUT), DM, MTOK, DM, DM, 0, e, 1); }
    xcd_barrier(xb);
    mlp_block(p, lds, xb, 1);

}

extern "C" void kernel_launch(void* const* d_in, const int* in_sizes, int n_in, void* d_out, int out_size, void* d_ws, size_t ws_size, hipStream_t stream) {
    static int grid_blocks = 0;
    if (grid_blocks == 0) {
        if (n_in != 20 || ws_size < WS_NEED) { fprintf(stderr, "kernel_launch: unexpected n_in %d or ws_size %zu (need %zu)\n", n_in, ws_size, (size_t)WS_NEED); grid_blocks = -1; return; }
        int dev = 0, cus = 0, per_cu = 0;
        (void)hipGetDevice(&dev);
        (void)hipDeviceGetAttribute(&cus, hipDeviceAttributeMultiprocessorCount, dev);
        if (hipFuncSetAttribute((const void*)mega_fwd, hipFuncAttributeMaxDynamicSharedMemorySize, LDS_BYTES) != hipSuccess) { fprintf(stderr, "kernel_launch: hipFuncSetAttribute failed\n"); }
        if (hipOccupancyMaxActiveBlocksPerMultiprocessor(&per_cu, (const void*)mega_fwd, 512, LDS_BYTES) != hipSuccess || per_cu < 1) { fprintf(stderr, "kernel_launch: occupancy query says %d\n", per_cu); per_cu = 1; }
        (void)hipGetLastError();
        grid_blocks = cus * per_cu;
    }
    if (grid_blocks < 0) return;
    (void)hipMemsetAsync((char*)d_ws + OFF_BAR, 0, 16384 + SZ_MOD64 + SZ_CNT, stream);
    Params p{};
    const float** pp = (const float**)&p;
    for (int i = 0; i < 20; ++i) pp[i] = (const float*)d_in[i];
    p.out = (float*)d_out; p.ws = (unsigned char*)d_ws;
    void* args[] = {&p};
    hipError_t e = hipLaunchCooperativeKernel((const void*)mega_fwd, dim3(grid_blocks), dim3(512), args, LDS_BYTES, stream);
    if (e != hipSuccess) fprintf(stderr, "cooperative launch failed: %s (grid %d)\n", hipGetErrorString(e), grid_blocks);
}
```

Measured before the change: 3.515 ms.

## Fuse mLSTM head norm and output gate into mLSTM store and out-projection GEMM

```diff
diff --git a/kernel.hip b/kernel.hip
--- a/kernel.hip
+++ b/kernel.hip
@@ -30,8 +30,9 @@
 constexpr size_t OFF_LF = OFF_LI + 4ull * 8 * 4096 * 4;
 constexpr size_t OFF_XCH = OFF_LF + 4ull * 8 * 4096 * 4;
 constexpr size_t SZ_XCH1 = 64ull * 256 * 8 * 4;
-constexpr size_t OFF_W = 8ull << 20;
-static_assert(OFF_XCH + 4 * SZ_XCH1 <= OFF_W, "ctl region");
+constexpr size_t OFF_SS = OFF_XCH + 4 * SZ_XCH1;
+constexpr size_t OFF_W = 11ull << 20;
+static_assert(OFF_SS + (size_t)16384 * 64 * 4 <= OFF_W, "ctl region");
 constexpr size_t OFF_W_AIN = OFF_W;
 constexpr size_t OFF_W_AOUT = OFF_W_AIN + 6144ull * 2048 * 2;
 constexpr size_t OFF_W_BIN = OFF_W_AOUT + 2048ull * 2048 * 2;
@@ -49,7 +50,10 @@
 constexpr size_t WS_NEED = S0_END;
 
 constexpr int L_XB = 148864;
-constexpr int LDS_BYTES = L_XB + 64;
+constexpr int L_HS = L_XB + 64;
+constexpr int HS_RS = 80;
+constexpr int LDS_BYTES = L_HS + 128 * HS_RS;
+constexpr int L_RT = 131072;
 
 typedef __bf16 bf16x2_t __attribute__((ext_vector_type(2)));
 __device__ __forceinline__ unsigned cvt_pk_bf16(float lo, float hi) { const bf16x2_t r = __builtin_convertvector((f32x2){lo, hi}, bf16x2_t); return __builtin_bit_cast(unsigned, r); }
@@ -221,6 +225,19 @@
             PG8_BAR; PG8_WAIT_L(0); PG8_MMA(1, 0, At, B0); PG8_BAR; PG8_SCHED;
             PG8_STAGE(PG8_SB(1, 1), b3 + hstepB, voffB);
             PG8_WAIT_V(6); PG8_BAR; PG8_MMA(1, 1, At, B1); PG8_BAR;
+            if constexpr (Epi::HEADSCALE) {
+                if (t & 2) {
+                    const LAS float* rt = (const LAS float*)(lds + L_RT) + (t >> 2);
+#pragma unroll
+                    for (int ai = 0; ai < 2; ++ai)
+#pragma unroll
+                        for (int m = 0; m < 4; ++m) { const float f = rt[(ai * HALF + wr * 64 + m * 16 + fr) * 8];
+#pragma unroll
+                            for (int bj = 0; bj < 2; ++bj)
+#pragma unroll
+                                for (int n = 0; n < 2; ++n) acc[ai][bj][m][n] *= f; }
+                }
+            }
         }
         if constexpr (!Epi::AFTER_DRAIN) E(acc, cur, wr, wc, fr, fq);
         if (!has_next) break;
@@ -255,7 +272,7 @@
 
 template <bool IN_F32>
 struct EpiResid {
-    static constexpr bool PERM = true, NOSWAP = false, AFTER_DRAIN = false;
+    static constexpr bool PERM = true, NOSWAP = false, AFTER_DRAIN = false, HEADSCALE = false;
     const void* Xin; bf16_t* Xout; const float* gate;
     __device__ __forceinline__ void operator()(const AccT& acc, const Unit& u, int wr, int wc, int fr, int fq) const {
         const int row0 = u.pm * BM + wr * 64 + fr, col0 = u.pn * BM + wc * 32 + 8 * fq;
@@ -288,7 +305,7 @@
 };
 template <bool IN_F32, bool FINAL>
 struct EpiResidNorm {
-    static constexpr bool PERM = true, NOSWAP = false, AFTER_DRAIN = true;
+    static constexpr bool PERM = true, NOSWAP = false, AFTER_DRAIN = true, HEADSCALE = IN_F32;
     const void* Xin; bf16_t* Xout; const float* gate; const float* modn; bf16_t* H; const float* fg; float* OUT; unsigned* X; unsigned* cnt;
     __device__ __forceinline__ void fused(AccT& acc, const Unit& u, int wr, int wc, int fr, int fq, LAS unsigned char* lds) const {
         const int tid = opaque_tid(), wid = tid >> 6, lane = tid & 63;
@@ -367,7 +384,7 @@
     }
 };
 struct EpiSqRelu {
-    static constexpr bool PERM = true, NOSWAP = false, AFTER_DRAIN = false;
+    static constexpr bool PERM = true, NOSWAP = false, AFTER_DRAIN = false, HEADSCALE = false;
     bf16_t* O;
     __device__ __forceinline__ void operator()(const AccT& acc, const Unit& u, int wr, int wc, int fr, int fq) const {
         const int row0 = u.pm * BM + wr * 64 + fr, col0 = u.pn * BM + wc * 32 + 8 * fq;
@@ -384,7 +401,7 @@
     }
 };
 struct EpiProj {
-    static constexpr bool PERM = true, NOSWAP = false, AFTER_DRAIN = false;
+    static constexpr bool PERM = true, NOSWAP = false, AFTER_DRAIN = false, HEADSCALE = false;
     bf16_t *Q, *Kn, *KT, *VT, *O; int pn_off;
     __device__ __forceinline__ void operator()(const AccT& acc, const Unit& u, int wr, int wc, int fr, int fq) const {
         const int row0 = u.pm * BM + wr * 64 + fr;
@@ -434,7 +451,7 @@
     }
 };
 struct EpiVT {
-    static constexpr bool PERM = false, NOSWAP = true, AFTER_DRAIN = false;
+    static constexpr bool PERM = false, NOSWAP = true, AFTER_DRAIN = false, HEADSCALE = false;
     bf16_t* VT;
     __device__ __forceinline__ void operator()(const AccT& acc, const Unit& u, int wr, int wc, int fr, int fq) const {
         const int bb = u.pm >> 4, s0 = (u.pm & 15) * BM + wr * 64 + 4 * fq, feat0 = u.pn * BM + wc * 32 + fr;
@@ -450,7 +467,7 @@
     }
 };
 struct EpiRgIn {
-    static constexpr bool PERM = true, NOSWAP = false, AFTER_DRAIN = false;
+    static constexpr bool PERM = true, NOSWAP = false, AFTER_DRAIN = false, HEADSCALE = false;
     bf16_t *XB, *GB;
     __device__ __forceinline__ void operator()(const AccT& acc, const Unit& u, int wr, int wc, int fr, int fq) const {
         const int row0 = u.pm * BM + wr * 64 + fr; const bool isg = u.pn >= 8;
@@ -471,7 +488,7 @@
     }
 };
 struct EpiGate {
-    static constexpr bool PERM = false, NOSWAP = false, AFTER_DRAIN = false;
+    static constexpr bool PERM = false, NOSWAP = false, AFTER_DRAIN = false, HEADSCALE = false;
     const bf16_t* XC; const float *b_ra, *b_ri, *lam; unsigned* AU;
     __device__ __forceinline__ void operator()(const AccT& acc, const Unit& u, int wr, int wc, int fr, int fq) const {
         const int row0 = u.pm * BM + wr * 64 + fr, ch0 = u.pn * HALF + wc * 32 + 4 * fq;
@@ -501,11 +518,15 @@
     }
 };
 
-__device__ __forceinline__ void transpose_item(const float* src, int ldsrc, bf16_t* dst, int lddst, int kt, int ntile, LAS float* scr, int lane) {
+__device__ __forceinline__ void transpose_item(const float* src, int ldsrc, bf16_t* dst, int lddst, int kt, int ntile, LAS float* scr, int lane, const float* kscale = nullptr) {
     const int k0 = kt * 64, n0 = ntile * 64, l16 = lane & 15, l4 = lane >> 4;
     f32x4 tv[16];
 #pragma unroll
     for (int i = 0; i < 16; ++i) tv[i] = *(const f32x4*)(src + (size_t)(k0 + l4 + 4 * i) * ldsrc + n0 + 4 * l16);
+    if (kscale) {
+#pragma unroll
+        for (int i = 0; i < 16; ++i) tv[i] *= kscale[k0 + l4 + 4 * i];
+    }
 #pragma unroll
     for (int i = 0; i < 16; ++i) { const int kk = l4 + 4 * i; const f32x4 v = tv[i];
         LAS float* d = scr + kk * 65 + 4 * l16; d[0] = v[0]; d[1] = v[1]; d[2] = v[2]; d[3] = v[3]; }
@@ -549,7 +570,7 @@
         int r = it;
         if (r < I_GEMV) { if (do_gemv) gemv_item(p, MOD, r, scr, lane); continue; } r -= I_GEMV;
         if (r < I_AIN) { transpose_item(p.a_w_in, INA, (bf16_t*)(ws + OFF_W_AIN), 2048, r / 96, r % 96, scr, lane); continue; } r -= I_AIN;
-        if (r < I_SQ) { transpose_item(p.a_w_out, 2048, (bf16_t*)(ws + OFF_W_AOUT), 2048, r / 32, r % 32, scr, lane); continue; } r -= I_SQ;
+        if (r < I_SQ) { transpose_item(p.a_w_out, 2048, (bf16_t*)(ws + OFF_W_AOUT), 2048, r / 32, r % 32, scr, lane, p.a_norm_g); continue; } r -= I_SQ;
         if (r < I_SQ) { transpose_item(p.b_w_out, 2048, (bf16_t*)(ws + OFF_W_BOUT), 2048, r / 32, r % 32, scr, lane); continue; } r -= I_SQ;
         if (r < I_BIN) { transpose_item(p.b_w_in, 4096, (bf16_t*)(ws + OFF_W_BIN), 2048, r / 64, r % 64, scr, lane); continue; } r -= I_BIN;
         if (r < 2 * I_MLP) { const int l = r / I_MLP, q = r % I_MLP; transpose_item(p.mlp_w1 + (size_t)l * DM * DFF, DFF, (bf16_t*)(ws + OFF_W_1) + (size_t)l * DFF * DM, DM, q / 128, q % 128, scr, lane); continue; } r -= 2 * I_MLP;
@@ -673,7 +694,7 @@
 constexpr int RS = 272;
 constexpr int L_Q = 0, L_K = 34816, L_KT = 69632, L_VT = 104448, L_CT = 117504  , L_SC = 143616  ;
 constexpr int SC_FLOATS = 656;
-__device__ __forceinline__ void mlstm_phase(LAS unsigned char* lds, const bf16_t* Q, const bf16_t* Kn, const bf16_t* KT, const bf16_t* VT, const float* LI, const float* LF, bf16_t* HH) {
+__device__ __forceinline__ void mlstm_phase(LAS unsigned char* lds, const bf16_t* Q, const bf16_t* Kn, const bf16_t* KT, const bf16_t* VT, const float* LI, const float* LF, bf16_t* HH, const bf16_t* O, float* SS) {
     const int tid = opaque_tid(), lane = tid & 63, w = __builtin_amdgcn_readfirstlane(tid >> 6), fr = lane & 15, fq = lane >> 4;
     for (int item = blockIdx.x; item < NBATCH * NH * 8; item += gridDim.x) {
         const int xcd = item & 7, slot = item >> 3, eb = slot & 7, bh = xcd * 4 + (slot >> 3), hh = bh & 7, bb = bh >> 3;
@@ -686,6 +707,9 @@
         const bf16_t* gVT = VT + ((size_t)(bb * 8 + hh) * 256 + eb * 32) * SEQ;
         const float* gLI = LI + (size_t)(bb * 8 + hh) * SEQ; const float* gLF = LF + (size_t)(bb * 8 + hh) * SEQ;
         bf16_t* gH = HH + (size_t)bb * SEQ * DM + hh * 256 + eb * 32;
+        const bf16_t* gO = O + (size_t)bb * SEQ * DM + hh * 256 + eb * 32;
+        float* gSS = SS + (size_t)bb * SEQ * 64 + hh * 8 + eb;
+        u32x4 ro;
         u32x4 rq[4], rk[4], rkt[4], rvt; f32x2 rli = {0.f, 0.f}, rlf = {0.f, 0.f};
         const int prow = tid >> 4, pseg = tid & 15;
         float m_prev = 0.f;
@@ -693,7 +717,8 @@
             _Pragma("unroll") for (int i = 0; i < 4; ++i) { const int row = prow + 32 * i; \
                 rq[i] = *(const u32x4*)(gQ + (size_t)(s0_ + row) * 1024 + pseg * 8); rk[i] = *(const u32x4*)(gK + (size_t)(s0_ + row) * 1024 + pseg * 8); \
                 rkt[i] = *(const u32x4*)(gKT + (size_t)row * SEQ + s0_ + pseg * 8); } \
-            rvt = *(const u32x4*)(gVT + (size_t)prow * SEQ + s0_ + pseg * 8); } while (0)
+            rvt = *(const u32x4*)(gVT + (size_t)prow * SEQ + s0_ + pseg * 8); \
+            ro = *(const u32x4*)(gO + (size_t)(s0_ + (tid >> 2)) * DM + (tid & 3) * 8); } while (0)
 #define ML_LOADG(c_) do { rli = *(const f32x2*)(gLI + (c_) * CH + 2 * lane); rlf = *(const f32x2*)(gLF + (c_) * CH + 2 * lane); } while (0)
 #define ML_SCALARS(sb_) do { LAS float* sA_ = (LAS float*)(lds + L_SC + (sb_) * (SC_FLOATS * 4)); \
             const float c1 = rlf[0] + rlf[1]; float incl = c1; \
@@ -727,6 +752,7 @@
                     o.z = cvt_pk_bf16(bf_lo(v.z) * wk1[0], bf_hi(v.z) * wk1[1]); o.w = cvt_pk_bf16(bf_lo(v.w) * wk1[2], bf_hi(v.w) * wk1[3]);
                     *(LAS u32x4*)(lds + L_KT + row * RS + pseg * 16) = o; }
                 *(LAS u32x4*)(lds + L_VT + prow * RS + pseg * 16) = rvt;
+                *(LAS u32x4*)(lds + L_HS + (tid >> 2) * HS_RS + (tid & 3) * 16) = ro;
             }
             WG_BARRIER_LDS();
             if (c + 1 < NCHUNK) ML_LOAD(c + 1);
@@ -777,8 +803,14 @@
                 const int s0 = c * CH;
 #pragma unroll
                 for (int j = 0; j < 4; ++j) { const float den = __shfl(acc2[2][j], lane & 48); const float thr = __expf(-(b4[j] + mx4[j]));
-                    const float inv = 1.0f / fmaxf(fabsf(den), thr); bf16_t* hp = gH + (size_t)(s0 + 16 * w + 4 * fq + j) * DM + fr;
-                    const unsigned hw = cvt_pk_bf16(acc2[0][j] * inv, acc2[1][j] * inv); hp[0] = (bf16_t)(hw & 0xffffu); hp[16] = (bf16_t)(hw >> 16); }
+                    const float inv = 1.0f / fmaxf(fabsf(den), thr); const int tr = 16 * w + 4 * fq + j; bf16_t* hp = gH + (size_t)(s0 + tr) * DM + fr;
+                    const float h0 = acc2[0][j] * inv, h1 = acc2[1][j] * inv;
+                    float ps = h0 * h0 + h1 * h1;
+                    ps += __shfl_xor(ps, 1); ps += __shfl_xor(ps, 2); ps += __shfl_xor(ps, 4); ps += __shfl_xor(ps, 8);
+                    if (fr == 0) gSS[(size_t)(s0 + tr) * 64] = ps;
+                    const LAS bf16_t* so = (const LAS bf16_t*)(lds + L_HS + tr * HS_RS);
+                    const float o0 = __uint_as_float((unsigned)so[fr] << 16), o1 = __uint_as_float((unsigned)so[16 + fr] << 16);
+                    const unsigned hw = cvt_pk_bf16(h0 * sigmoidf_(o0), h1 * sigmoidf_(o1)); hp[0] = (bf16_t)(hw & 0xffffu); hp[16] = (bf16_t)(hw >> 16); }
             }
             if (w < 4) {
                 const float decay = sMisc[2];
@@ -916,6 +948,22 @@
     }
 }
 
+__device__ __forceinline__ void build_head_scale_table(LAS unsigned char* lds, const float* SS, const int round) {
+    const int tid = opaque_tid();
+    if (tid < 256) {
+        const int c = blockIdx.x, pm = 32 * round + 4 * (c & 7) + (c >> 6);
+        const f32x4* sp = (const f32x4*)(SS + ((size_t)pm * 256 + tid) * 64);
+        LAS float* rt = (LAS float*)(lds + L_RT) + tid * 8;
+        float prev = 0.f;
+#pragma unroll 1
+        for (int h = 0; h < 8; ++h) { const f32x4 a = sp[2 * h], b = sp[2 * h + 1];
+            const float ms = (((a[0] + a[1]) + (a[2] + a[3])) + ((b[0] + b[1]) + (b[2] + b[3]))) * (1.0f / DV) + EPS;
+            if (h > 0) rt[h - 1] = prev * sqrtf(ms);
+            prev = rsqrtf(ms); }
+        rt[7] = prev;
+    }
+    WG_BARRIER_LDS();
+}
 __device__ __forceinline__ void mlp_block(const Params& p, LAS unsigned char* lds, const XcdBarrier& xb, const int layer) {
     unsigned char* ws = p.ws;
     bf16_t* XR = (bf16_t*)(ws + OFF_XR);
@@ -961,12 +1009,14 @@
     { EpiProj e{(bf16_t*)(ws + S0_Q), (bf16_t*)(ws + S0_K), (bf16_t*)(ws + S0_KT), (bf16_t*)(ws + S0_VT), (bf16_t*)(ws + S0_O), 16};
       gemm_phase(lds, (const bf16_t*)(ws + S0_HB), DM, (const bf16_t*)(ws + OFF_W_AIN) + (size_t)4096 * DM, DM, MTOK, 2048, DM, 0, e); }
     xcd_barrier(xb);
-    mlstm_phase(lds, (const bf16_t*)(ws + S0_Q), (const bf16_t*)(ws + S0_K), (const bf16_t*)(ws + S0_KT), (const bf16_t*)(ws + S0_VT), (const float*)(ws + OFF_LI), (const float*)(ws + OFF_LF), (bf16_t*)(ws + S0_HH));
+    mlstm_phase(lds, (const bf16_t*)(ws + S0_Q), (const bf16_t*)(ws + S0_K), (const bf16_t*)(ws + S0_KT), (const bf16_t*)(ws + S0_VT), (const float*)(ws + OFF_LI), (const float*)(ws + OFF_LF),
+                (bf16_t*)(ws + S0_AB), (const bf16_t*)(ws + S0_O), (float*)(ws + OFF_SS));
     xcd_barrier(xb);
-    headnorm_phase((const bf16_t*)(ws + S0_HH), (const bf16_t*)(ws + S0_O), p.a_norm_g, (bf16_t*)(ws + S0_AB));
-    xcd_barrier(xb);
+    build_head_scale_table(lds, (const float*)(ws + OFF_SS), 0);
     { EpiResidNorm<true, false> e{p.x, XR, MOD + 0 * 4 * 6144 + 4096, MOD + 1 * 4 * 6144, (bf16_t*)(ws + SM_HB), nullptr, nullptr, (unsigned*)(ws + OFF_XCH), (unsigned*)(ws + OFF_CNT)};
-      gemm_phase(lds, (const bf16_t*)(ws + S0_AB), DM, (const bf16_t*)(ws + OFF_W_AOUT), DM, MTOK, DM, DM, 0, e, 0);
+      gemm_phase(lds, (const bf16_t*)(ws + S0_AB), DM, (const bf16_t*)(ws + OFF_W_AOUT), DM, MTOK, DM, DM, 0, e, 0); }
+    build_head_scale_table(lds, (const float*)(ws + OFF_SS), 1);
+    { EpiResidNorm<true, false> e{p.x, XR, MOD + 0 * 4 * 6144 + 4096, MOD + 1 * 4 * 6144, (bf16_t*)(ws + SM_HB), nullptr, nullptr, (unsigned*)(ws + OFF_XCH), (unsigned*)(ws + OFF_CNT)};
       gemm_phase(lds, (const bf16_t*)(ws + S0_AB), DM, (const bf16_t*)(ws + OFF_W_AOUT), DM, MTOK, DM, DM, 0, e, 1); }
     xcd_barrier(xb);
     mlp_block(p, lds, xb, 0);
```

New measurement: 3.506 ms. No clear change (-0.3%).
